# Performance work log

Hardware: AMD Instinct MI355X
Metric: run time of the kernel (lower is better)

The kernel has to match this reference:

```python
"""One inference step of a hybrid diffusion / flow-matching backbone (4 interleaved layers).

Layer i uses token mixer (i mod 2):
  0 -> bidirectional Hyena (order 2) gated long convolution via FFT
  1 -> grouped-query attention (per-head RMS-normed q/k, 2-D axial rotary on latent tokens,
       swept in 128-query blocks)
Every layer is followed by a dense SwiGLU FFN. Pre-RMSNorm + adaLN (shift, scale, gate from
SiLU(c) via a per-layer linear map) on every sub-layer; plain residual adds; one final RMSNorm.
Context tokens are an un-noised prefix processed with the SAME weights, modulated by c_ctx,
reading only context tokens. Latent tokens attend to latent + all context keys in one softmax;
the Hyena mixer treats context and latent as two separate sequences.

Inputs:
  x_prompt (BATCH, SEQ, D_MODEL)          context tokens of new requests (group i)
  x_sample (DEC_BATCH, DEC_SEQ, D_MODEL)  noisy latent tokens (group ii), grid width GRID_W
  cache_k  (DEC_BATCH, N_ATTN_LAYERS, PAST_LEN, N_KV_HEADS, HEAD_DIM)  cached context keys (normed, no rotary)
  cache_v  (DEC_BATCH, N_ATTN_LAYERS, PAST_LEN, N_KV_HEADS, HEAD_DIM)  cached context values
  c        (DEC_BATCH, D_MODEL)           conditioning vector of latent requests
  c_ctx    (D_MODEL,)                     learned constant conditioning of context tokens
  + weights
Outputs (tuple):
  y_prompt (BATCH, SEQ, D_MODEL)
  y_sample (DEC_BATCH, DEC_SEQ, D_MODEL)
  new_k    (BATCH, N_ATTN_LAYERS, SEQ, N_KV_HEADS, HEAD_DIM)
  new_v    (BATCH, N_ATTN_LAYERS, SEQ, N_KV_HEADS, HEAD_DIM)
"""
import math
import jax, jax.numpy as jnp
from jax import lax

D_MODEL = 1024
BATCH = 16
SEQ = 256
DEPTH = 4
DEC_BATCH = 4
DEC_SEQ = 1024
PAST_LEN = 512

GRID_W = 64
N_MIXERS = 2
N_HYENA_LAYERS = (DEPTH + N_MIXERS - 1) // N_MIXERS
N_ATTN_LAYERS = DEPTH // N_MIXERS
HEAD_DIM = 128
N_HEADS = D_MODEL // HEAD_DIM
N_KV_HEADS = 2
GROUP = N_HEADS // N_KV_HEADS
QKV_DIM = (N_HEADS + 2 * N_KV_HEADS) * HEAD_DIM
Q_BLOCK = 128
ROPE_THETA = 10000.0
D_FF = ((8 * D_MODEL + 3 * 256 - 1) // (3 * 256)) * 256
N_BANDS = 16
FILTER_EMB = 1 + 2 * N_BANDS
FILTER_HIDDEN = 64
DECAY_TARGET = 1e-2
FAST_DECAY_PCT = 0.3
SLOW_DECAY_PCT = 1.5
MIN_DECAY = math.log(DECAY_TARGET) / SLOW_DECAY_PCT
MAX_DECAY = math.log(DECAY_TARGET) / FAST_DECAY_PCT
EPS = 1e-6


def rmsnorm(x, g):
    x32 = x.astype(jnp.float32)
    y = x32 * lax.rsqrt(jnp.mean(x32 * x32, axis=-1, keepdims=True) + EPS)
    return (y * g.astype(jnp.float32)).astype(x.dtype)


def adaln(cond, w, b):
    m = jax.nn.silu(cond) @ w + b
    return jnp.split(m[..., None, :], 6, axis=-1)


def modulate(x, g, shift, scale):
    return rmsnorm(x, g) * (1.0 + scale) + shift


def short_conv3(z, w, b):
    zp = jnp.pad(z, ((0, 0), (1, 1), (0, 0)))
    return zp[:, :-2] * w[0] + zp[:, 1:-1] * w[1] + zp[:, 2:] * w[2] + b


def hyena_filters(L, w1, b1, freq, w2, b2, w3):
    f32 = jnp.float32
    t = jnp.arange(L, dtype=f32) / L
    bands = jnp.arange(1, N_BANDS + 1, dtype=f32)
    ang = 2.0 * math.pi * t[:, None] * bands[None, :]
    feats = jnp.concatenate([t[:, None], jnp.cos(ang), jnp.sin(ang)], axis=-1)
    freq = freq.astype(f32)
    h = jnp.sin(freq[0] * (feats @ w1.astype(f32) + b1.astype(f32)))
    h = jnp.sin(freq[1] * (h @ w2.astype(f32) + b2.astype(f32)))
    h = h @ w3.astype(f32)
    deltas = jnp.abs(jnp.linspace(MIN_DECAY, MAX_DECAY, D_MODEL, dtype=f32))
    window = jnp.exp(-t[:, None] * deltas[None, :])
    h_f = h[:, :D_MODEL] * window
    h_b = h[:, D_MODEL:] * window * (jnp.arange(L) > 0).astype(f32)[:, None]
    norm = jnp.sqrt(jnp.sum(h_f * h_f + h_b * h_b, axis=0, keepdims=True) + EPS)
    return h_f / norm, h_b / norm


def bidir_long_conv(u, h_f, h_b, bias):
    L = u.shape[1]
    n = 2 * L
    u32 = u.astype(jnp.float32)
    Hf = jnp.fft.rfft(h_f, n=n, axis=0)
    Hb = jnp.fft.rfft(h_b, n=n, axis=0)
    y_f = jnp.fft.irfft(jnp.fft.rfft(u32, n=n, axis=1) * Hf, n=n, axis=1)[:, :L]
    y_b = jnp.flip(jnp.fft.irfft(jnp.fft.rfft(jnp.flip(u32, axis=1), n=n, axis=1) * Hb, n=n, axis=1)[:, :L], axis=1)
    return (y_f + y_b + u32 * bias.astype(jnp.float32)).astype(u.dtype)


def hyena_mixer(h, w_in, conv_w, conv_b, f_w1, f_b1, f_freq, f_w2, f_b2, f_w3, bias, w_out):
    L = h.shape[1]
    z = short_conv3(h @ w_in, conv_w, conv_b)
    x0, x1, v = jnp.split(z, 3, axis=-1)
    h_f, h_b = hyena_filters(L, f_w1, f_b1, f_freq, f_w2, f_b2, f_w3)
    y = x0 * bidir_long_conv(x1 * v, h_f, h_b, bias)
    return y @ w_out


def qkv_heads(h, w_qkv, q_g, k_g):
    B, T, _ = h.shape
    qkv = h @ w_qkv
    q = qkv[..., :N_HEADS * HEAD_DIM].reshape(B, T, N_HEADS, HEAD_DIM)
    k = qkv[..., N_HEADS * HEAD_DIM:(N_HEADS + N_KV_HEADS) * HEAD_DIM].reshape(B, T, N_KV_HEADS, HEAD_DIM)
    v = qkv[..., (N_HEADS + N_KV_HEADS) * HEAD_DIM:].reshape(B, T, N_KV_HEADS, HEAD_DIM)
    return rmsnorm(q, q_g), rmsnorm(k, k_g), v


def axial_rope_tables(T):
    ROWS = T // GRID_W
    row = jnp.repeat(jnp.arange(ROWS), GRID_W).astype(jnp.float32)
    col = jnp.tile(jnp.arange(GRID_W), ROWS).astype(jnp.float32)
    half = HEAD_DIM // 2
    freqs = ROPE_THETA ** (-jnp.arange(0, half, 2, dtype=jnp.float32) / half)
    ang = jnp.concatenate([row[:, None] * freqs[None, :], col[:, None] * freqs[None, :]], axis=-1)
    return jnp.cos(ang), jnp.sin(ang)


def apply_rope(x, cos, sin):
    B, T, H, Dh = x.shape
    xr = x.astype(jnp.float32).reshape(B, T, H, Dh // 2, 2)
    a, b = xr[..., 0], xr[..., 1]
    c = cos[None, :, None, :]
    s = sin[None, :, None, :]
    out = jnp.stack([a * c - b * s, a * s + b * c], axis=-1)
    return out.reshape(B, T, H, Dh).astype(x.dtype)


def block_attention(q, k, v):
    B, Tq, _, _ = q.shape
    nblk = Tq // Q_BLOCK
    scale = HEAD_DIM ** -0.5
    qb = q.reshape(B, nblk, Q_BLOCK, N_KV_HEADS, GROUP, HEAD_DIM).swapaxes(0, 1)
    k32 = k.astype(jnp.float32)

    def one_block(qblk):
        s = jnp.einsum('bqkgd,bskd->bkgqs', qblk.astype(jnp.float32), k32) * scale
        p = jax.nn.softmax(s, axis=-1)
        return jnp.einsum('bkgqs,bskd->bqkgd', p.astype(v.dtype), v)

    o = lax.map(one_block, qb)
    return o.swapaxes(0, 1).reshape(B, Tq, N_HEADS * HEAD_DIM)


def swiglu(h, wg, wu, wd):
    return (jax.nn.silu(h @ wg) * (h @ wu)) @ wd


def setup_inputs(seed: int = 0) -> dict:
    key = jax.random.key(seed)
    ks = jax.random.split(key, 32)
    f32 = jnp.float32

    def nrm(k, shape, s):
        return jax.random.normal(k, shape, f32) * s

    D = D_MODEL
    NH, NA = N_HYENA_LAYERS, N_ATTN_LAYERS
    return {
        "x_prompt": nrm(ks[0], (BATCH, SEQ, D), 1.0),
        "x_sample": nrm(ks[1], (DEC_BATCH, DEC_SEQ, D), 1.0),
        "cache_k": nrm(ks[2], (DEC_BATCH, NA, PAST_LEN, N_KV_HEADS, HEAD_DIM), 1.0),
        "cache_v": nrm(ks[3], (DEC_BATCH, NA, PAST_LEN, N_KV_HEADS, HEAD_DIM), 1.0),
        "c": nrm(ks[4], (DEC_BATCH, D), 1.0),
        "c_ctx": nrm(ks[5], (D,), 1.0),
        "mod_w": nrm(ks[6], (DEPTH, D, 6 * D), 0.5 * D ** -0.5),
        "mod_b": nrm(ks[7], (DEPTH, 6 * D), 0.02),
        "norm_mix": 1.0 + nrm(ks[8], (DEPTH, D), 0.02),
        "norm_ffn": 1.0 + nrm(ks[9], (DEPTH, D), 0.02),
        "hy_w_in": nrm(ks[10], (NH, D, 3 * D), D ** -0.5),
        "hy_conv_w": nrm(ks[11], (NH, 3, 3 * D), 3 ** -0.5),
        "hy_conv_b": nrm(ks[12], (NH, 3 * D), 0.02),
        "hy_f_w1": nrm(ks[13], (NH, FILTER_EMB, FILTER_HIDDEN), FILTER_EMB ** -0.5),
        "hy_f_b1": nrm(ks[14], (NH, FILTER_HIDDEN), 0.02),
        "hy_f_freq": 1.0 + nrm(ks[15], (NH, 2, FILTER_HIDDEN), 0.02),
        "hy_f_w2": nrm(ks[16], (NH, FILTER_HIDDEN, FILTER_HIDDEN), FILTER_HIDDEN ** -0.5),
        "hy_f_b2": nrm(ks[17], (NH, FILTER_HIDDEN), 0.02),
        "hy_f_w3": nrm(ks[18], (NH, FILTER_HIDDEN, 2 * D), FILTER_HIDDEN ** -0.5),
        "hy_bias": nrm(ks[19], (NH, D), 0.1),
        "hy_w_out": nrm(ks[20], (NH, D, D), D ** -0.5),
        "at_w_qkv": nrm(ks[21], (NA, D, QKV_DIM), D ** -0.5),
        "at_q_norm": 1.0 + nrm(ks[22], (NA, HEAD_DIM), 0.02),
        "at_k_norm": 1.0 + nrm(ks[23], (NA, HEAD_DIM), 0.02),
        "at_w_out": nrm(ks[24], (NA, N_HEADS * HEAD_DIM, D), (N_HEADS * HEAD_DIM) ** -0.5),
        "ffn_w_gate": nrm(ks[25], (DEPTH, D, D_FF), D ** -0.5),
        "ffn_w_up": nrm(ks[26], (DEPTH, D, D_FF), D ** -0.5),
        "ffn_w_down": nrm(ks[27], (DEPTH, D_FF, D), D_FF ** -0.5),
        "final_norm": 1.0 + nrm(ks[28], (D,), 0.02),
    }


def reference(x_prompt, x_sample, cache_k, cache_v, c, c_ctx,
              mod_w, mod_b, norm_mix, norm_ffn,
              hy_w_in, hy_conv_w, hy_conv_b, hy_f_w1, hy_f_b1, hy_f_freq, hy_f_w2, hy_f_b2, hy_f_w3,
              hy_bias, hy_w_out,
              at_w_qkv, at_q_norm, at_k_norm, at_w_out,
              ffn_w_gate, ffn_w_up, ffn_w_down, final_norm):
    y_p = x_prompt
    y_s = x_sample
    cos_s, sin_s = axial_rope_tables(y_s.shape[1])
    new_k_list, new_v_list = [], []

    for i in range(DEPTH):
        sh_p, sc_p, g_p, sh2_p, sc2_p, g2_p = adaln(c_ctx, mod_w[i], mod_b[i])
        sh_s, sc_s, g_s, sh2_s, sc2_s, g2_s = adaln(c, mod_w[i], mod_b[i])
        h_p = modulate(y_p, norm_mix[i], sh_p, sc_p)
        h_s = modulate(y_s, norm_mix[i], sh_s, sc_s)
        j = i // N_MIXERS
        if i % N_MIXERS == 0:
            hy = (hy_w_in[j], hy_conv_w[j], hy_conv_b[j], hy_f_w1[j], hy_f_b1[j], hy_f_freq[j],
                  hy_f_w2[j], hy_f_b2[j], hy_f_w3[j], hy_bias[j], hy_w_out[j])
            m_p = hyena_mixer(h_p, *hy)
            m_s = hyena_mixer(h_s, *hy)
        else:
            q_p, k_p, v_p = qkv_heads(h_p, at_w_qkv[j], at_q_norm[j], at_k_norm[j])
            new_k_list.append(k_p)
            new_v_list.append(v_p)
            m_p = block_attention(q_p, k_p, v_p) @ at_w_out[j]
            q_s, k_s, v_s = qkv_heads(h_s, at_w_qkv[j], at_q_norm[j], at_k_norm[j])
            q_s = apply_rope(q_s, cos_s, sin_s)
            k_s = apply_rope(k_s, cos_s, sin_s)
            k_all = jnp.concatenate([k_s, cache_k[:, j]], axis=1)
            v_all = jnp.concatenate([v_s, cache_v[:, j]], axis=1)
            m_s = block_attention(q_s, k_all, v_all) @ at_w_out[j]
        y_p = y_p + g_p * m_p
        y_s = y_s + g_s * m_s
        f_p = modulate(y_p, norm_ffn[i], sh2_p, sc2_p)
        f_s = modulate(y_s, norm_ffn[i], sh2_s, sc2_s)
        y_p = y_p + g2_p * swiglu(f_p, ffn_w_gate[i], ffn_w_up[i], ffn_w_down[i])
        y_s = y_s + g2_s * swiglu(f_s, ffn_w_gate[i], ffn_w_up[i], ffn_w_down[i])

    y_prompt = rmsnorm(y_p, final_norm)
    y_sample = rmsnorm(y_s, final_norm)
    new_k = jnp.stack(new_k_list, axis=1)
    new_v = jnp.stack(new_v_list, axis=1)
    return (y_prompt, y_sample, new_k, new_v)
```

## Files before the change

kernel.hip:

```cpp
#include <hip/hip_runtime.h>
#include <hip/hip_cooperative_groups.h>
#include <cstdio>
#include <cstdint>
namespace cg = cooperative_groups;

typedef unsigned short bf16_t;
typedef short bf16x8 __attribute__((ext_vector_type(8)));
typedef float f32x4 __attribute__((ext_vector_type(4)));
typedef unsigned u32x4 __attribute__((ext_vector_type(4)));
typedef float f32x16 __attribute__((ext_vector_type(16)));

constexpr int D = 1024, MTOK = 8192, NPR = 4096;
constexpr int DFF = 2816, QKVD = 1536;
constexpr float EPS = 1e-6f;
constexpr float MIN_DECAY = -3.0701134573253944f, MAX_DECAY = -15.350567286626972f;

constexpr size_t MiB = 1u << 20;
constexpr size_t WS_MOD = 1 * MiB, WS_MODP = 2 * MiB, WS_FSQP = 6 * MiB, WS_RNORM = 7 * MiB, WS_FILT = 8 * MiB;
constexpr size_t WS_WIN = 28 * MiB, WS_WHO = 40 * MiB, WS_WQKV = 44 * MiB, WS_WAO = 50 * MiB, WS_WGU = 54 * MiB, WS_WDN = 98 * MiB;
constexpr size_t WS_Y = 120 * MiB, WS_XN = 152 * MiB, WS_R = 168 * MiB;
constexpr size_t WS_ZT = WS_R, WS_YG = WS_R + 48 * MiB, WS_P1 = WS_R + 64 * MiB;
constexpr size_t P1_HALF = (size_t)MTOK * D;
constexpr size_t WS_QKV = WS_R, WS_Q = WS_R + 24 * MiB, WS_KP = WS_R + 40 * MiB, WS_VP = WS_R + 42 * MiB, WS_O = WS_R + 44 * MiB;
constexpr size_t WS_H = WS_R;
constexpr size_t WS_KS = WS_R + 96 * MiB, WS_VS = WS_R + 102 * MiB, WS_FRG = WS_R + 108 * MiB, WS_END = WS_R + 130 * MiB;
constexpr size_t FRG_J = 11 * MiB / 2, FRG_L1 = (size_t)1024 * (4 * 256 + 40);
constexpr size_t FILT_J = 10 * MiB / 4;
constexpr size_t FILT_L1 = 1024 * 512;

constexpr int LDS_BYTES = 147456;

struct Params {
  const float* in[29];
  float* out;
  unsigned char* ws;
  int ph_lo, ph_hi;
};
enum { I_XP = 0, I_XS, I_CK, I_CV, I_C, I_CCTX, I_MODW, I_MODB, I_NMIX, I_NFFN, I_HWIN, I_HCW, I_HCB, I_FW1, I_FB1, I_FFREQ, I_FW2, I_FB2, I_FW3,
       I_HBIAS, I_HWOUT, I_WQKV, I_QN, I_KN, I_WAO, I_WG, I_WU, I_WD, I_FN };

__device__ __forceinline__ bf16_t f2bf(float f) { unsigned u = __float_as_uint(f); u += 0x7FFFu + ((u >> 16) & 1u); return (bf16_t)(u >> 16); }
__device__ __forceinline__ float bf2f(bf16_t b) { return __uint_as_float(((unsigned)b) << 16); }
__device__ __forceinline__ unsigned pack2(float lo, float hi) { return (unsigned)f2bf(lo) | ((unsigned)f2bf(hi) << 16); }
__device__ __forceinline__ float wave_sum(float v) {
#pragma unroll
  for (int o = 32; o >= 1; o >>= 1) v += __shfl_xor(v, o);
  return v;
}
__device__ __forceinline__ float wave_max(float v) {
#pragma unroll
  for (int o = 32; o >= 1; o >>= 1) v = fmaxf(v, __shfl_xor(v, o));
  return v;
}
__device__ __forceinline__ int tidx() { int t = threadIdx.x; asm volatile("" : "+v"(t)); return t; }
__device__ __forceinline__ int cond_of(int m) { return m < NPR ? 4 : ((m - NPR) >> 10); }
__device__ __forceinline__ float silu_f(float x) { return x / (1.f + expf(-x)); }
__device__ __forceinline__ float sin_rev(float r) { return __builtin_amdgcn_sinf(r - rintf(r)); }
__device__ __forceinline__ float cos_rev(float r) { return __builtin_amdgcn_cosf(r - rintf(r)); }
constexpr float INV_2PI = 0.15915494309189535f;

struct TileDesc { const float* src; bf16_t* dst; int K, N, k0, n0, mode; };
constexpr int H_WIN = 16 * 24, H_WHO = 16 * 8, H_WQKV = 16 * 12, H_WAO = 16 * 8, H_G = 2 * 16 * 22, H_DN = 2 * 44 * 8;
constexpr int NT_CVT_HALF = H_WIN + H_WHO + H_WQKV + H_WAO + 2 * H_G + H_DN;
__device__ __forceinline__ TileDesc cvt_decode(const Params& p, int t, int late) {
  TileDesc d;
  if (t < H_WIN) { const int l = late, r = t; d.src = p.in[I_HWIN] + (size_t)l * D * 3072; d.dst = (bf16_t*)(p.ws + WS_WIN) + (size_t)l * 3072 * D; d.K = D; d.N = 3072; d.k0 = (r / 24) * 64; d.n0 = (r % 24) * 128; d.mode = 0; return d; }
  t -= H_WIN;
  if (t < H_WHO) { const int l = late, r = t; d.src = p.in[I_HWOUT] + (size_t)l * D * D; d.dst = (bf16_t*)(p.ws + WS_WHO) + (size_t)l * D * D; d.K = D; d.N = D; d.k0 = (r / 8) * 64; d.n0 = (r % 8) * 128; d.mode = 0; return d; }
  t -= H_WHO;
  if (t < H_WQKV) { const int l = late, r = t; d.src = p.in[I_WQKV] + (size_t)l * D * QKVD; d.dst = (bf16_t*)(p.ws + WS_WQKV) + (size_t)l * QKVD * D; d.K = D; d.N = QKVD; d.k0 = (r / 12) * 64; d.n0 = (r % 12) * 128; d.mode = 0; return d; }
  t -= H_WQKV;
  if (t < H_WAO) { const int l = late, r = t; d.src = p.in[I_WAO] + (size_t)l * D * D; d.dst = (bf16_t*)(p.ws + WS_WAO) + (size_t)l * D * D; d.K = D; d.N = D; d.k0 = (r / 8) * 64; d.n0 = (r % 8) * 128; d.mode = 0; return d; }
  t -= H_WAO;
  if (t < 2 * H_G) { const int up = t >= H_G ? 1 : 0; t -= up * H_G; const int l = 2 * late + t / (16 * 22), r = t % (16 * 22);
    d.src = p.in[up ? I_WU : I_WG] + (size_t)l * D * DFF; d.dst = (bf16_t*)(p.ws + WS_WGU) + (size_t)l * 2 * DFF * D; d.K = D; d.N = DFF; d.k0 = (r / 22) * 64; d.n0 = (r % 22) * 128; d.mode = 1 + up; return d; }
  t -= 2 * H_G;
  { const int l = 2 * late + t / (44 * 8), r = t % (44 * 8); d.src = p.in[I_WD] + (size_t)l * DFF * D; d.dst = (bf16_t*)(p.ws + WS_WDN) + (size_t)l * D * DFF; d.K = DFF; d.N = D; d.k0 = (r / 8) * 64; d.n0 = (r % 8) * 128; d.mode = 0; return d; }
}
__device__ __forceinline__ void cvt_load(const TileDesc& d, int tid, f32x4 (&v)[4]) {
  const int r = tid >> 5, c4 = (tid & 31) * 4;
#pragma unroll
  for (int h = 0; h < 4; ++h) v[h] = *(const f32x4*)(d.src + (size_t)(d.k0 + r + 16 * h) * d.N + d.n0 + c4);
}
__device__ __forceinline__ void cvt_to_lds(float* tile, int tid, const f32x4 (&v)[4]) {
  const int r = tid >> 5, c4 = (tid & 31) * 4;
#pragma unroll
  for (int h = 0; h < 4; ++h) { float* q = tile + (r + 16 * h) * 129 + c4; q[0] = v[h][0]; q[1] = v[h][1]; q[2] = v[h][2]; q[3] = v[h][3]; }
}
__device__ __forceinline__ void cvt_store(const TileDesc& cur, const float* tile, int tid) {
  const int n = tid >> 2, kc = (tid & 3) * 16;
  u32x4 w0, w1;
  w0.x = pack2(tile[(kc + 0) * 129 + n], tile[(kc + 1) * 129 + n]); w0.y = pack2(tile[(kc + 2) * 129 + n], tile[(kc + 3) * 129 + n]);
  w0.z = pack2(tile[(kc + 4) * 129 + n], tile[(kc + 5) * 129 + n]); w0.w = pack2(tile[(kc + 6) * 129 + n], tile[(kc + 7) * 129 + n]);
  w1.x = pack2(tile[(kc + 8) * 129 + n], tile[(kc + 9) * 129 + n]); w1.y = pack2(tile[(kc + 10) * 129 + n], tile[(kc + 11) * 129 + n]);
  w1.z = pack2(tile[(kc + 12) * 129 + n], tile[(kc + 13) * 129 + n]); w1.w = pack2(tile[(kc + 14) * 129 + n], tile[(kc + 15) * 129 + n]);
  const int ng = cur.n0 + n;
  const int row = cur.mode == 0 ? ng : ((ng >> 7) * 256 + (ng & 127) + (cur.mode == 2 ? 128 : 0));
  bf16_t* o = cur.dst + (size_t)row * cur.K + cur.k0 + kc;
  *(u32x4*)o = w0; *(u32x4*)(o + 8) = w1;
}
__device__ void cvt_all(const Params& p, float* lds_f, int late, int start, int count, int stride) {
  const int tid = tidx();
  float* tileA = lds_f; float* tileB = lds_f + 64 * 129 + 64;
  if (count <= 0) return;
  TileDesc d0 = cvt_decode(p, start, late), d1 = d0;
  f32x4 va[4], vb[4];
  cvt_load(d0, tid, va);
  if (count > 1) { d1 = cvt_decode(p, start + stride, late); cvt_load(d1, tid, vb); }
  __syncthreads();
  for (int i = 0;; i += 2) {
    cvt_to_lds(tileA, tid, va);
    const TileDesc ca = d0;
    const bool hasA = i + 2 < count;
    if (hasA) { d0 = cvt_decode(p, start + (i + 2) * stride, late); cvt_load(d0, tid, va); }
    __syncthreads();
    cvt_store(ca, tileA, tid);
    if (i + 1 >= count) break;
    cvt_to_lds(tileB, tid, vb);
    const TileDesc cb = d1;
    const bool hasB = i + 3 < count;
    if (hasB) { d1 = cvt_decode(p, start + (i + 3) * stride, late); cvt_load(d1, tid, vb); }
    __syncthreads();
    cvt_store(cb, tileB, tid);
    if (!hasA) break;
  }
  __syncthreads();
}

constexpr int NT_MOD = 4 * 3 * 16;
__device__ void task_mod(const Params& p, int t, float* sl  ) {
  const int tid = tidx();
  const int l = t / 48, rem = t % 48, cb = rem / 16, kc = rem % 16;
  __syncthreads();
  if (tid < 320) {
    const int j = tid >> 6, k = kc * 64 + (tid & 63);
    const float x = j < 4 ? p.in[I_C][j * D + k] : p.in[I_CCTX][k];
    sl[tid] = silu_f(x);
  }
  __syncthreads();
  const int n = cb * 2048 + tid * 4;
  const float* w = p.in[I_MODW] + ((size_t)l * D + kc * 64) * 6144 + n;
  f32x4 a0 = {0.f, 0.f, 0.f, 0.f}, a1 = a0, a2 = a0, a3 = a0, a4 = a0;
#pragma unroll 8
  for (int k = 0; k < 64; ++k) {
    const f32x4 wv = *(const f32x4*)(w + (size_t)k * 6144);
    a0 += wv * sl[k]; a1 += wv * sl[64 + k]; a2 += wv * sl[128 + k]; a3 += wv * sl[192 + k]; a4 += wv * sl[256 + k];
  }
  float* o = (float*)(p.ws + WS_ZT) + ((size_t)(kc * 4 + l) * 5) * 6144 + n;
  *(f32x4*)o = a0; *(f32x4*)(o + 6144) = a1; *(f32x4*)(o + 2 * 6144) = a2; *(f32x4*)(o + 3 * 6144) = a3; *(f32x4*)(o + 4 * 6144) = a4;
}

constexpr int NT_FILT = 320;
constexpr int FL_H1 = 0, FL_H2 = 4160, FL_W1 = 8320, FL_W2 = FL_W1 + 2112, FL_W3 = FL_W2 + 4096, FL_END = FL_W3 + 16384;
__device__ void task_filt(const Params& p, int t, float* fl) {
  const int tid = tidx(), lane = tid & 63, wid = __builtin_amdgcn_readfirstlane(tid >> 6);
  const int combo = t >> 3, nchunk = t & 7;
  const int j = combo / 20, r = combo % 20;
  const int lsel = r < 4 ? 0 : 1, tchunk = r < 4 ? r : r - 4, L = lsel ? 1024 : 256;
  const int tt = lane, tpos = tchunk * 64 + tt;
  const float tn = (float)tpos / (float)L;
  float* h1 = fl + FL_H1; float* h2 = fl + FL_H2; float* w1 = fl + FL_W1; float* w2 = fl + FL_W2; float* w3 = fl + FL_W3;
  const float* b1 = p.in[I_FB1] + j * 64; const float* fr = p.in[I_FFREQ] + j * 128; const float* b2 = p.in[I_FB2] + j * 64;
  __syncthreads();
  {
    const f32x4* g1 = (const f32x4*)(p.in[I_FW1] + (size_t)j * 33 * 64); const f32x4* g2 = (const f32x4*)(p.in[I_FW2] + (size_t)j * 64 * 64);
    const float* g3 = p.in[I_FW3] + (size_t)j * 64 * 2048 + nchunk * 256;
    for (int i = tid; i < 528; i += 512) ((f32x4*)w1)[i] = g1[i];
    for (int i = tid; i < 1024; i += 512) ((f32x4*)w2)[i] = g2[i];
#pragma unroll
    for (int h = 0; h < 8; ++h) { const int i = tid + 512 * h, v = i >> 6, c4 = (i & 63) * 4; *(f32x4*)(w3 + v * 256 + c4) = *(const f32x4*)(g3 + (size_t)v * 2048 + c4); }
  }
  __syncthreads();
  const int u0 = wid * 8;
  {
    float acc[8];
#pragma unroll
    for (int uu = 0; uu < 8; ++uu) acc[uu] = tn * w1[u0 + uu];
#pragma unroll 4
    for (int b = 1; b <= 16; ++b) {
      const float rev = tn * (float)b;
      const float cs = cos_rev(rev), sn = sin_rev(rev);
#pragma unroll
      for (int uu = 0; uu < 8; ++uu) acc[uu] += cs * w1[b * 64 + u0 + uu] + sn * w1[(16 + b) * 64 + u0 + uu];
    }
#pragma unroll
    for (int uu = 0; uu < 8; ++uu) h1[tt * 65 + u0 + uu] = sin_rev(INV_2PI * (fr[u0 + uu] * (acc[uu] + b1[u0 + uu])));
  }
  __syncthreads();
  {
    float acc[8];
#pragma unroll
    for (int uu = 0; uu < 8; ++uu) acc[uu] = 0.f;
#pragma unroll 8
    for (int v = 0; v < 64; ++v) {
      const float hv = h1[tt * 65 + v];
#pragma unroll
      for (int uu = 0; uu < 8; ++uu) acc[uu] += hv * w2[v * 64 + u0 + uu];
    }
#pragma unroll
    for (int uu = 0; uu < 8; ++uu) h2[tt * 65 + u0 + uu] = sin_rev(INV_2PI * (fr[64 + u0 + uu] * (acc[uu] + b2[u0 + uu])));
  }
  __syncthreads();
  float* fsq = (float*)(p.ws + WS_FSQP) + ((size_t)((j * 2 + lsel) * 16 + tchunk)) * 2048;
  const int nb = nchunk * 256 + wid * 32;
  float acc[32];
#pragma unroll
  for (int q = 0; q < 32; ++q) acc[q] = 0.f;
#pragma unroll 4
  for (int v = 0; v < 64; ++v) {
    const float hv = h2[tt * 65 + v];
    const float* wr = w3 + v * 256 + wid * 32;
#pragma unroll
    for (int q = 0; q < 32; ++q) acc[q] += hv * wr[q];
  }
#pragma unroll
  for (int q = 0; q < 32; ++q) {
    const int n = nb + q, c = n & 1023; const bool isb = n >= 1024;
    const float delta = fabsf(MIN_DECAY + (MAX_DECAY - MIN_DECAY) * ((float)c / 1023.f));
    float val = acc[q] * __expf(-tn * delta);
    if (isb && tpos == 0) val = 0.f;
    bf16_t* rec = (bf16_t*)(p.ws + WS_FRG) + (size_t)j * FRG_J + (lsel ? FRG_L1 : 0) + (size_t)c * (4 * L + 40);
    if (isb && tpos == 0) rec[0] = 0;
    else { const int i = isb ? (L + tpos) : (L - tpos); const bf16_t bv = f2bf(val); rec[i] = bv; rec[2 * L + 40 + i - 1] = bv; }
    acc[q] = val * val;
  }
  __syncthreads();
#pragma unroll
  for (int q = 0; q < 32; ++q) h1[(wid * 32 + q) * 65 + lane] = acc[q];
  __syncthreads();
  if (tid < 256) { float s = 0.f; for (int k = 0; k < 64; ++k) s += h1[tid * 65 + ((k + tid) & 63)]; fsq[nchunk * 256 + tid] = s; }
}

__device__ void phase_p0(const Params& p, unsigned char* lds) {
  float* fl = (float*)lds;
  const int G = gridDim.x, b = blockIdx.x, tid = tidx();
  for (int t = b; t < NT_FILT + NT_MOD / 2; t += G) {
    __syncthreads();
    if (t < NT_FILT) task_filt(p, t, fl);
    else task_mod(p, t - NT_FILT, fl);
  }
  cvt_all(p, fl, 0, b, (NT_CVT_HALF - b + G - 1) / G, G);
  {
    bf16_t* KS = (bf16_t*)(p.ws + WS_KS); bf16_t* VS = (bf16_t*)(p.ws + WS_VS);
    const int n = 4 * 2 * 512 * 256;
    for (int i = b * 512 + tid; i < n; i += G * 512) {
      const int e = i & 255, pos = (i >> 8) & 511, j = (i >> 17) & 1, bb = i >> 18;
      const size_t o = ((size_t)(j * 4 + bb) * 1536 + 1024 + pos) * 256 + e;
      KS[o] = f2bf(p.in[I_CK][i]); VS[o] = f2bf(p.in[I_CV][i]);
    }
  }
}

__device__ void mod_finalize(const Params& p, int late) {
  const int G = gridDim.x, b = blockIdx.x, tid = tidx();
  float* MOD = (float*)(p.ws + WS_MOD); const float* MP = (const float*)(p.ws + WS_ZT);
  for (int i = late * (2 * 5 * 6144) + b * 512 + tid; i < (late + 1) * (2 * 5 * 6144); i += G * 512) {
    const int n = i % 6144, l = i / (5 * 6144);
    float s = p.in[I_MODB][l * 6144 + n];
#pragma unroll
    for (int kc = 0; kc < 16; ++kc) s += MP[(size_t)kc * (4 * 5 * 6144) + i];
    MOD[i] = s;
  }
}
__device__ void phase_p0b(const Params& p) {
  const int G = gridDim.x, b = blockIdx.x, tid = tidx();
  mod_finalize(p, 0);
  float* RN = (float*)(p.ws + WS_RNORM); const float* FS = (const float*)(p.ws + WS_FSQP);
  for (int i = b * 512 + tid; i < 4096; i += G * 512) {
    const int c = i & 1023, jl = i >> 10, nch = (jl & 1) ? 16 : 4;
    float s = 0.f;
    for (int ch = 0; ch < nch; ++ch) s += FS[((size_t)jl * 16 + ch) * 2048 + c] + FS[((size_t)jl * 16 + ch) * 2048 + 1024 + c];
    RN[i] = 1.f / sqrtf(s + EPS);
  }
}

__device__ void phase_nm(const Params& p, int layer, int which, bool addp) {
  const int lane = tidx() & 63, wid = tidx() >> 6;
  float* Y = (float*)(p.ws + WS_Y); const bf16_t* P1 = (const bf16_t*)(p.ws + WS_P1); bf16_t* XN = (bf16_t*)(p.ws + WS_XN);
  const float* g = p.in[which ? I_NFFN : I_NMIX] + layer * D;
  const int stride = gridDim.x * 8;
  for (int ma = blockIdx.x * 8 + wid; ma < MTOK; ma += 2 * stride) {
    const int mb = ma + stride; const bool hb = mb < MTOK;
    f32x4 v[2][4]; uint2 pa[2][4], pb[2][4];
#pragma unroll
    for (int r = 0; r < 2; ++r) {
      const int m = r == 0 ? ma : (hb ? mb : ma);
      const float* src = layer == 0 ? (m < NPR ? p.in[I_XP] + (size_t)m * D : p.in[I_XS] + (size_t)(m - NPR) * D) : Y + (size_t)m * D;
#pragma unroll
      for (int i = 0; i < 4; ++i) { v[r][i] = *(const f32x4*)(src + i * 256 + lane * 4);
        if (addp) { pa[r][i] = *(const uint2*)(P1 + (size_t)m * D + i * 256 + lane * 4); pb[r][i] = *(const uint2*)(P1 + P1_HALF + (size_t)m * D + i * 256 + lane * 4); } }
    }
#pragma unroll
    for (int r = 0; r < 2; ++r) if (r == 0 || hb) {
      const int m = r == 0 ? ma : mb;
      float ss = 0.f;
#pragma unroll
      for (int i = 0; i < 4; ++i) {
        if (addp) {
          v[r][i][0] += __uint_as_float(pa[r][i].x << 16) + __uint_as_float(pb[r][i].x << 16); v[r][i][1] += __uint_as_float(pa[r][i].x & 0xFFFF0000u) + __uint_as_float(pb[r][i].x & 0xFFFF0000u);
          v[r][i][2] += __uint_as_float(pa[r][i].y << 16) + __uint_as_float(pb[r][i].y << 16); v[r][i][3] += __uint_as_float(pa[r][i].y & 0xFFFF0000u) + __uint_as_float(pb[r][i].y & 0xFFFF0000u);
          *(f32x4*)(Y + (size_t)m * D + i * 256 + lane * 4) = v[r][i]; }
        ss += v[r][i][0] * v[r][i][0] + v[r][i][1] * v[r][i][1] + v[r][i][2] * v[r][i][2] + v[r][i][3] * v[r][i][3]; }
      ss = wave_sum(ss);
      const float rs = rsqrtf(ss * (1.f / D) + EPS);
      const float* mod = (const float*)(p.ws + WS_MOD) + (size_t)(layer * 5 + cond_of(m)) * 6144 + which * 3072;
#pragma unroll
      for (int i = 0; i < 4; ++i) {
        const int k = i * 256 + lane * 4;
        const f32x4 gg = *(const f32x4*)(g + k), sh = *(const f32x4*)(mod + k), sc = *(const f32x4*)(mod + 1024 + k);
        float o[4];
#pragma unroll
        for (int e = 0; e < 4; ++e) o[e] = (v[r][i][e] * rs * gg[e]) * (1.f + sc[e]) + sh[e];
        uint2 w; w.x = pack2(o[0], o[1]); w.y = pack2(o[2], o[3]);
        *(uint2*)(XN + (size_t)m * D + k) = w;
      }
    }
  }
}

__device__ void phase_final(const Params& p) {
  const int lane = tidx() & 63, wid = tidx() >> 6;
  const float* Y = (const float*)(p.ws + WS_Y);
  const float* g = p.in[I_FN];
  for (int m = blockIdx.x * 8 + wid; m < MTOK; m += gridDim.x * 8) {
    const float* y = Y + (size_t)m * D;
    f32x4 v[4]; float ss = 0.f;
#pragma unroll
    for (int i = 0; i < 4; ++i) { v[i] = *(const f32x4*)(y + i * 256 + lane * 4);
      { const bf16_t* P1 = (const bf16_t*)(p.ws + WS_P1); const uint2 pa = *(const uint2*)(P1 + (size_t)m * D + i * 256 + lane * 4), pb = *(const uint2*)(P1 + P1_HALF + (size_t)m * D + i * 256 + lane * 4);
        v[i][0] += __uint_as_float(pa.x << 16) + __uint_as_float(pb.x << 16); v[i][1] += __uint_as_float(pa.x & 0xFFFF0000u) + __uint_as_float(pb.x & 0xFFFF0000u);
        v[i][2] += __uint_as_float(pa.y << 16) + __uint_as_float(pb.y << 16); v[i][3] += __uint_as_float(pa.y & 0xFFFF0000u) + __uint_as_float(pb.y & 0xFFFF0000u); }
      ss += v[i][0] * v[i][0] + v[i][1] * v[i][1] + v[i][2] * v[i][2] + v[i][3] * v[i][3]; }
    ss = wave_sum(ss);
    const float r = rsqrtf(ss * (1.f / D) + EPS);
#pragma unroll
    for (int i = 0; i < 4; ++i) {
      const int k = i * 256 + lane * 4;
      const f32x4 gg = *(const f32x4*)(g + k);
      f32x4 o; o[0] = v[i][0] * r * gg[0]; o[1] = v[i][1] * r * gg[1]; o[2] = v[i][2] * r * gg[2]; o[3] = v[i][3] * r * gg[3];
      *(f32x4*)(p.out + (size_t)m * D + k) = o;
    }
  }
}


namespace pg8 {
#define PG8_LAS __attribute__((address_space(3)))
constexpr int BM = 256, BK = 64, HALF = 128, HTB = HALF * BK * 2, STAGE_BYTES = 8 * HTB, NXCD = 8, WGM = 8;
__host__ __device__ __forceinline__ int lds_byte(int r, int c) { const int st = (r >> 4) * 2 + (c >> 5), rr = r & 15, cc = c & 31, ob = rr * 64 + cc * 2; return st * 1024 + (ob ^ (((ob >> 9) & 1) << 5)); }
__host__ __device__ __forceinline__ void stage_rc(int b, int& R, int& C) { const int st = b / 1024, sb = b % 1024, swz = sb ^ (((sb >> 9) & 1) << 5); R = (st >> 1) * 16 + swz / 64; C = (st & 1) * 32 + (swz % 64) / 2; }
__host__ __device__ __forceinline__ int perm32(int rho) { const int n = rho >> 4, i = rho & 15; return 8 * (i >> 2) + 4 * n + (i & 3); }
struct Unit { int pm, pn, ks; };
struct Gemm { const bf16_t* A; const bf16_t* Bt; int M, N, K, ld; };
struct StaticOrder {
    int nM, nN, nwg, G, c, KS;
    __device__ void init(int M, int N, int KS_, int G_, int c_) { nM = M / BM; KS = KS_; nN = (N / BM) * KS_; nwg = nM * nN; G = G_; c = c_; }
    __device__ bool next(int i, Unit& u) const {
        const long L = (long)i * G + c; if (L >= nwg) return false;
        int wgid = (int)L; { const int q = nwg / NXCD, r = nwg % NXCD, xcd = wgid % NXCD, off = wgid / NXCD; wgid = (xcd < r ? xcd * (q + 1) : r * (q + 1) + (xcd - r) * q) + off; }
        const int nig = WGM * nN, gid = wgid / nig, fm = gid * WGM, gsz = (nM - fm) < WGM ? (nM - fm) : WGM;
        u.pm = fm + ((wgid % nig) % gsz); const int pn2 = (wgid % nig) / gsz; u.pn = pn2 / KS; u.ks = pn2 % KS; return true;
    }
    __device__ __forceinline__ void a_ready(const Unit&) const {}
    __device__ __forceinline__ void done(const Unit&) const {}
};
__device__ __forceinline__ unsigned cvt_pk_bf16(float lo, float hi) { unsigned r; asm volatile("v_cvt_pk_bf16_f32 %0, %1, %2" : "=v"(r) : "v"(lo), "v"(hi)); return r; }
struct EpiBf16 {
    static constexpr bool PERM = true, AFTER_DRAIN = false;
    bf16_t* O; int ldc;
    __device__ __forceinline__ void operator()(const f32x4 (&acc)[2][2][4][2], const Unit& u, int wr, int wc, int fr, int fq) const {
        const int row0 = u.pm * BM + wr * 64 + fr, col0 = u.pn * BM + wc * 32 + 8 * fq;
#pragma unroll
        for (int ai = 0; ai < 2; ++ai)
#pragma unroll
            for (int m = 0; m < 4; ++m) { bf16_t* rowp = O + (size_t)(row0 + ai * HALF + m * 16) * ldc + col0;
#pragma unroll
                for (int bj = 0; bj < 2; ++bj) { const f32x4 v0 = acc[ai][bj][m][0], v1 = acc[ai][bj][m][1];
                    u32x4 w; w.x = cvt_pk_bf16(v0[0], v0[1]); w.y = cvt_pk_bf16(v0[2], v0[3]); w.z = cvt_pk_bf16(v1[0], v1[1]); w.w = cvt_pk_bf16(v1[2], v1[3]);
                    *(u32x4*)(rowp + bj * HALF) = w; } }
    }
};
struct EpiSwiglu {
    static constexpr bool PERM = true, AFTER_DRAIN = false;
    bf16_t* H;
    __device__ __forceinline__ void operator()(const f32x4 (&acc)[2][2][4][2], const Unit& u, int wr, int wc, int fr, int fq) const {
        const int row0 = u.pm * BM + wr * 64 + fr, col0 = u.pn * HALF + wc * 32 + 8 * fq;
#pragma unroll
        for (int ai = 0; ai < 2; ++ai)
#pragma unroll
            for (int m = 0; m < 4; ++m) {
                float h[8];
#pragma unroll
                for (int n = 0; n < 2; ++n)
#pragma unroll
                    for (int e = 0; e < 4; ++e) { const float gv = acc[ai][0][m][n][e], uv = acc[ai][1][m][n][e]; h[4 * n + e] = gv * __builtin_amdgcn_rcpf(1.f + __expf(-gv)) * uv; }
                u32x4 w; w.x = cvt_pk_bf16(h[0], h[1]); w.y = cvt_pk_bf16(h[2], h[3]); w.z = cvt_pk_bf16(h[4], h[5]); w.w = cvt_pk_bf16(h[6], h[7]);
                *(u32x4*)(H + (size_t)(row0 + ai * HALF + m * 16) * DFF + col0) = w; }
    }
};
struct EpiGate {
    static constexpr bool PERM = true, AFTER_DRAIN = false;
    bf16_t* P; const float* gate;
    __device__ __forceinline__ void operator()(const f32x4 (&acc)[2][2][4][2], const Unit& u, int wr, int wc, int fr, int fq) const {
        const int row0 = u.pm * BM + wr * 64 + fr, col0 = u.pn * BM + wc * 32 + 8 * fq;
        bf16_t* const dstb = P + (size_t)u.ks * P1_HALF;
#pragma unroll
        for (int ai = 0; ai < 2; ++ai)
#pragma unroll
            for (int m = 0; m < 4; ++m) { const int row = row0 + ai * HALF + m * 16; const float* gp = gate + cond_of(row) * 6144 + col0; bf16_t* rowp = dstb + (size_t)row * D + col0;
#pragma unroll
                for (int bj = 0; bj < 2; ++bj) { const f32x4 v0 = acc[ai][bj][m][0] * *(const f32x4*)(gp + bj * HALF), v1 = acc[ai][bj][m][1] * *(const f32x4*)(gp + bj * HALF + 4);
                    u32x4 w; w.x = cvt_pk_bf16(v0[0], v0[1]); w.y = cvt_pk_bf16(v0[2], v0[3]); w.z = cvt_pk_bf16(v1[0], v1[1]); w.w = cvt_pk_bf16(v1[2], v1[3]);
                    *(u32x4*)(rowp + bj * HALF) = w; } }
    }
};
template <class Epi, class Sched, bool ALIGN_EPI = false, bool SP2 = false>
__device__ __forceinline__ void gemm_phase(PG8_LAS unsigned char* lds, const Gemm g, const Sched& S, const Epi& E) {
    int tid_ = tidx();
    const int tid = tid_, wid = __builtin_amdgcn_readfirstlane(tid >> 6), lane = tid & 63, wr = wid >> 2, wc = wid & 3, fr = lane & 15, fq = lane >> 4;
    const int K = g.ld, nt = g.K / BK;
    unsigned voffA[2], voffB[2];
#pragma unroll
    for (int i = 0; i < 2; ++i) { int R, C; stage_rc(tid * 16 + i * 8192, R, C); const int Rb = Epi::PERM ? ((R & ~31) + perm32(R & 31)) : R;
        voffA[i] = (unsigned)(R * K + C) * 2u; voffB[i] = (unsigned)(Rb * K + C) * 2u; }
    const size_t kstep = (size_t)(BK * 2);
    const size_t hstep = (size_t)HALF * K * 2;
    const size_t tstep = 2 * hstep;
    const unsigned ldsw = (unsigned)wid * 1024u;
    const int aoff = lds_byte(wr * 64 + fr, fq * 8), boff = lds_byte(wc * 32 + fr, fq * 8);
#define PG8_SA(b, h) (((b) * 2 + (h)) * HTB)
#define PG8_SB(b, h) ((4 + (b) * 2 + (h)) * HTB)
#define PG8_STAGE(bufoff, gbase, voff) do { _Pragma("unroll") for (int _i = 0; _i < 2; ++_i) \
        __builtin_amdgcn_global_load_lds((const unsigned*)((const char*)(gbase) + (voff)[_i]), (PG8_LAS unsigned*)(lds + (bufoff) + ldsw + _i * 8192), 16, 0, 0); } while (0)
#define PG8_LDA(dst, b, h) do { _Pragma("unroll") for (int m = 0; m < 4; ++m) _Pragma("unroll") for (int k = 0; k < 2; ++k) dst[m][k] = *(const PG8_LAS bf16x8*)(lds + PG8_SA(b, h) + aoff + m * 2048 + k * 1024); } while (0)
#define PG8_LDB(dst, b, h) do { _Pragma("unroll") for (int n = 0; n < 2; ++n) _Pragma("unroll") for (int k = 0; k < 2; ++k) dst[n][k] = *(const PG8_LAS bf16x8*)(lds + PG8_SB(b, h) + boff + n * 2048 + k * 1024); } while (0)
#define PG8_MMA(ai, bj, At, Bt) do { __builtin_amdgcn_s_setprio(1); _Pragma("unroll") for (int m = 0; m < 4; ++m) _Pragma("unroll") for (int n = 0; n < 2; ++n) _Pragma("unroll") for (int k = 0; k < 2; ++k) \
        acc[ai][bj][m][n] = __builtin_amdgcn_mfma_f32_16x16x32_bf16(Bt[n][k], At[m][k], acc[ai][bj][m][n], 0, 0, 0); __builtin_amdgcn_s_setprio(0); } while (0)
#define PG8_WAIT_V(n) asm volatile("s_waitcnt vmcnt(" #n ")" ::: "memory")
#define PG8_WAIT_L(n) asm volatile("s_waitcnt lgkmcnt(" #n ")" ::: "memory")
#define PG8_BAR __builtin_amdgcn_s_barrier()
#define PG8_SCHED __builtin_amdgcn_sched_barrier(0)
    Unit cur, nxt; int ui = 0;
    if (!S.next(0, cur)) return;
    f32x4 acc[2][2][4][2];
#pragma unroll
    for (int a = 0; a < 2; ++a)
#pragma unroll
        for (int b = 0; b < 2; ++b)
#pragma unroll
            for (int m = 0; m < 4; ++m)
#pragma unroll
                for (int n = 0; n < 2; ++n) acc[a][b][m][n] = (f32x4){0.f, 0.f, 0.f, 0.f};
    bf16x8 At[4][2], B0[2][2], B1[2][2];
    const size_t ksb = (size_t)g.K * 2; const char* cA = (const char*)g.A + (size_t)cur.pm * tstep + cur.ks * ksb; const char* cB = (const char*)g.Bt + (size_t)cur.pn * tstep + cur.ks * ksb;
    S.a_ready(cur);
    if constexpr (SP2) {
        PG8_STAGE(PG8_SB(0, 0), cB, voffB); PG8_STAGE(PG8_SB(0, 1), cB + hstep, voffB); PG8_STAGE(PG8_SA(0, 0), cA, voffA); PG8_STAGE(PG8_SA(0, 1), cA + hstep, voffA);
        if (wr == 1) PG8_BAR;
        PG8_WAIT_V(2); PG8_BAR;
        PG8_STAGE(PG8_SB(1, 0), cB + kstep, voffB); PG8_STAGE(PG8_SA(1, 0), cA + kstep, voffA); PG8_STAGE(PG8_SB(1, 1), cB + hstep + kstep, voffB);
        PG8_WAIT_V(6); PG8_BAR;
    } else {
        PG8_STAGE(PG8_SB(0, 0), cB, voffB); PG8_STAGE(PG8_SA(0, 0), cA, voffA); PG8_STAGE(PG8_SB(0, 1), cB + hstep, voffB); PG8_STAGE(PG8_SA(0, 1), cA + hstep, voffA);
        if (wr == 1) PG8_BAR;
        PG8_WAIT_V(4); PG8_BAR;
        PG8_STAGE(PG8_SB(1, 0), cB + kstep, voffB); PG8_STAGE(PG8_SA(1, 0), cA + kstep, voffA); PG8_STAGE(PG8_SB(1, 1), cB + hstep + kstep, voffB);
        PG8_WAIT_V(6); PG8_BAR;
    }
    for (;;) {
        const bool has_next = S.next(ui + 1, nxt);
        const char* nA = has_next ? (const char*)g.A + (size_t)nxt.pm * tstep + nxt.ks * ksb : cA; const char* nB = has_next ? (const char*)g.Bt + (size_t)nxt.pn * tstep + nxt.ks * ksb : cB;
        for (int t = 0; t < nt; t += 2) {
            const bool last = (t == nt - 2);
            const char* a1 = cA + (size_t)(t + 1) * kstep;
            const char* a2 = last ? nA : cA + (size_t)(t + 2) * kstep; const char* b2 = last ? nB : cB + (size_t)(t + 2) * kstep;
            const char* a3 = a2 + kstep; const char* b3 = b2 + kstep;
            if (last && has_next) S.a_ready(nxt);
            if constexpr (SP2) {
            PG8_LDB(B0, 0, 0); PG8_LDB(B1, 0, 1); PG8_SCHED; PG8_LDA(At, 0, 0); PG8_STAGE(PG8_SA(1, 1), a1 + hstep, voffA);
            PG8_WAIT_V(8); PG8_WAIT_L(0); PG8_BAR; PG8_MMA(0, 0, At, B0); PG8_MMA(0, 1, At, B1); PG8_BAR; PG8_SCHED;
            PG8_LDA(At, 0, 1); PG8_STAGE(PG8_SB(0, 0), b2, voffB); PG8_STAGE(PG8_SB(0, 1), b2 + hstep, voffB); PG8_STAGE(PG8_SA(0, 0), a2, voffA);
            PG8_WAIT_V(8); PG8_WAIT_L(0); PG8_BAR; PG8_MMA(1, 0, At, B0); PG8_MMA(1, 1, At, B1); PG8_BAR; PG8_SCHED;
            PG8_LDB(B0, 1, 0); PG8_LDB(B1, 1, 1); PG8_SCHED; PG8_LDA(At, 1, 0); PG8_STAGE(PG8_SA(0, 1), a2 + hstep, voffA);
            PG8_WAIT_V(8); PG8_WAIT_L(0); PG8_BAR; PG8_MMA(0, 0, At, B0); PG8_MMA(0, 1, At, B1); PG8_BAR; PG8_SCHED;
            PG8_LDA(At, 1, 1); PG8_STAGE(PG8_SB(1, 0), b3, voffB); PG8_STAGE(PG8_SB(1, 1), b3 + hstep, voffB); PG8_STAGE(PG8_SA(1, 0), a3, voffA);
            PG8_WAIT_V(8); PG8_WAIT_L(0); PG8_BAR; PG8_MMA(1, 0, At, B0); PG8_MMA(1, 1, At, B1); PG8_BAR; PG8_SCHED;
            } else {
            PG8_LDB(B0, 0, 0); PG8_SCHED; PG8_LDA(At, 0, 0); PG8_STAGE(PG8_SA(1, 1), a1 + hstep, voffA);
            PG8_WAIT_L(8); PG8_BAR; PG8_WAIT_L(0); PG8_MMA(0, 0, At, B0); PG8_BAR; PG8_SCHED;
            PG8_LDB(B1, 0, 1); PG8_STAGE(PG8_SB(0, 0), b2, voffB);
            PG8_BAR; PG8_WAIT_L(0); PG8_MMA(0, 1, At, B1); PG8_BAR;
            PG8_LDA(At, 0, 1); PG8_STAGE(PG8_SA(0, 0), a2, voffA);
            PG8_BAR; PG8_WAIT_L(0); PG8_MMA(1, 0, At, B0); PG8_BAR; PG8_SCHED;
            PG8_STAGE(PG8_SB(0, 1), b2 + hstep, voffB);
            PG8_WAIT_V(6); PG8_BAR; PG8_MMA(1, 1, At, B1); PG8_BAR;
            PG8_LDB(B0, 1, 0); PG8_SCHED; PG8_LDA(At, 1, 0); PG8_STAGE(PG8_SA(0, 1), a2 + hstep, voffA);
            PG8_WAIT_L(8); PG8_BAR; PG8_WAIT_L(0); PG8_MMA(0, 0, At, B0); PG8_BAR; PG8_SCHED;
            PG8_LDB(B1, 1, 1); PG8_STAGE(PG8_SB(1, 0), b3, voffB);
            PG8_BAR; PG8_WAIT_L(0); PG8_MMA(0, 1, At, B1); PG8_BAR;
            PG8_LDA(At, 1, 1); PG8_STAGE(PG8_SA(1, 0), a3, voffA);
            PG8_BAR; PG8_WAIT_L(0); PG8_MMA(1, 0, At, B0); PG8_BAR; PG8_SCHED;
            PG8_STAGE(PG8_SB(1, 1), b3 + hstep, voffB);
            PG8_WAIT_V(6); PG8_BAR; PG8_MMA(1, 1, At, B1); PG8_BAR;
            }
        }
        if constexpr (ALIGN_EPI) { if (wr == 0) PG8_BAR; }
        if constexpr (!Epi::AFTER_DRAIN) { E(acc, cur, wr, wc, fr, fq); S.done(cur); }
        if (!has_next) break;
#pragma unroll
        for (int a = 0; a < 2; ++a)
#pragma unroll
            for (int b = 0; b < 2; ++b)
#pragma unroll
                for (int m = 0; m < 4; ++m)
#pragma unroll
                    for (int n = 0; n < 2; ++n) acc[a][b][m][n] = (f32x4){0.f, 0.f, 0.f, 0.f};
        cur = nxt; cA = nA; cB = nB; ++ui;
        if constexpr (ALIGN_EPI) { if (wr == 1) PG8_BAR; }
    }
    PG8_WAIT_V(0);
    if constexpr (!ALIGN_EPI) { if (wr == 0) PG8_BAR; }
    PG8_BAR;
    if constexpr (Epi::AFTER_DRAIN) { E.fused(acc, cur, wr, wc, fr, fq, lds, wid, lane); S.done(cur); }
#undef PG8_SA
#undef PG8_SB
#undef PG8_STAGE
#undef PG8_LDA
#undef PG8_LDB
#undef PG8_MMA
#undef PG8_WAIT_V
#undef PG8_WAIT_L
#undef PG8_BAR
#undef PG8_SCHED
}
}

template <class Epi>
__device__ __forceinline__ void gemm_run(unsigned char* lds, const bf16_t* A, const bf16_t* Bt, int M, int N, int Ktot, int KS, const Epi& E) {
    pg8::StaticOrder S; S.init(M, N, KS, (int)gridDim.x, (int)blockIdx.x);
    pg8::Gemm g; g.A = A; g.Bt = Bt; g.M = M; g.N = N; g.K = Ktot / KS; g.ld = Ktot;
    __syncthreads();
    pg8::gemm_phase<Epi, pg8::StaticOrder, true, true>((PG8_LAS unsigned char*)lds, g, S, E);
    __syncthreads();
}


#define LDSP __attribute__((address_space(3)))
constexpr int LC_FR = 0, LC_U = 66176, LC_X0 = LC_U + 20480, LC_S = LC_X0 + 20480, LC_Z = LC_S + 17408;
__device__ void phase_lc(const Params& p, int j, unsigned char* lds_) {
  LDSP unsigned char* lds = (LDSP unsigned char*)lds_;
  const int tid = tidx(), lane = tid & 63, wid = tid >> 6, n = lane & 31, hi = lane >> 5;
  const bf16_t* ZT = (const bf16_t*)(p.ws + WS_ZT); bf16_t* YG = (bf16_t*)(p.ws + WS_YG);
  const float* cw = p.in[I_HCW] + (size_t)j * 3 * 3072; const float* cb = p.in[I_HCB] + (size_t)j * 3072;
  for (int q = blockIdx.x; q < 1024; q += gridDim.x) {
    const int lsel = q < 512 ? 1 : 0, qq = q & 511, cg = qq >> 2, tb = (lsel ? 4 : 0) + (qq & 3);
    const int L = lsel ? 1024 : 256, P = L >> 5, REC = 4 * L + 40, c0 = cg * 8;
    const size_t m0 = (size_t)tb * 1024;
    __syncthreads();
    {
      const u32x4* src = (const u32x4*)((const bf16_t*)(p.ws + WS_FRG) + (size_t)j * FRG_J + (lsel ? FRG_L1 : 0) + (size_t)c0 * REC);
      LDSP u32x4* dst = (LDSP u32x4*)(lds + LC_FR);
      for (int i = tid; i < REC; i += 512) dst[i] = src[i];
    }
    for (int task = tid; task < 1024; task += 512) {
      const int ch = task >> 7, tok0 = (task & 127) * 8;
      const bool first = (tok0 & (L - 1)) == 0, last = ((tok0 + 8) & (L - 1)) == 0;
      float sc[3][8];
#pragma unroll
      for (int part = 0; part < 3; ++part) {
        const int chn = part * 1024 + c0 + ch;
        const bf16_t* z = ZT + (size_t)chn * MTOK + m0 + tok0;
        const u32x4 w = *(const u32x4*)z;
        float zv[10];
        zv[0] = first ? 0.f : bf2f(z[-1]); zv[9] = last ? 0.f : bf2f(z[8]);
        zv[1] = __uint_as_float(w.x << 16); zv[2] = __uint_as_float(w.x & 0xFFFF0000u); zv[3] = __uint_as_float(w.y << 16); zv[4] = __uint_as_float(w.y & 0xFFFF0000u);
        zv[5] = __uint_as_float(w.z << 16); zv[6] = __uint_as_float(w.z & 0xFFFF0000u); zv[7] = __uint_as_float(w.w << 16); zv[8] = __uint_as_float(w.w & 0xFFFF0000u);
        const float w0 = cw[chn], w1 = cw[3072 + chn], w2 = cw[2 * 3072 + chn], bb = cb[chn];
#pragma unroll
        for (int i = 0; i < 8; ++i) sc[part][i] = zv[i] * w0 + zv[i + 1] * w1 + zv[i + 2] * w2 + bb;
      }
      u32x4 xo, uo;
      xo.x = pack2(sc[0][0], sc[0][1]); xo.y = pack2(sc[0][2], sc[0][3]); xo.z = pack2(sc[0][4], sc[0][5]); xo.w = pack2(sc[0][6], sc[0][7]);
      uo.x = pack2(sc[1][0] * sc[2][0], sc[1][1] * sc[2][1]); uo.y = pack2(sc[1][2] * sc[2][2], sc[1][3] * sc[2][3]);
      uo.z = pack2(sc[1][4] * sc[2][4], sc[1][5] * sc[2][5]); uo.w = pack2(sc[1][6] * sc[2][6], sc[1][7] * sc[2][7]);
      const int po = (ch * 1280 + tok0 + 8 * (tok0 >> 5)) * 2;
      *(LDSP u32x4*)(lds + LC_U + po) = uo; *(LDSP u32x4*)(lds + LC_X0 + po) = xo;
    }
    if (tid < 4) ((LDSP unsigned*)(lds + LC_Z))[tid] = 0u;
    __syncthreads();
    f32x16 acc;
#pragma unroll
    for (int r = 0; r < 16; ++r) acc[r] = 0.f;
    {
      const int par = n & 1;
      LDSP const unsigned char* fa = lds + LC_FR + wid * (REC * 2) + (par ? (2 * L + 40) * 2 : 0) + 2 * (L - n - par + 8 * hi);
      LDSP const unsigned char* ub = lds + LC_U + wid * 2560 + (40 * n + 8 * hi) * 2;
      const int ti = n & (P - 1);
#define LC_LOAD(s_, AW, BF) do { const int dl_ = ((s_) >> 1) - (P - 1), ks_ = (s_) & 1; \
        LDSP const volatile unsigned* ap_ = (LDSP const volatile unsigned*)(fa + 2 * (-32 * dl_ + 16 * ks_)); \
        AW.x = ap_[0]; AW.y = ap_[1]; AW.z = ap_[2]; AW.w = ap_[3]; \
        LDSP const unsigned char* bp_ = ((unsigned)(ti - dl_) < (unsigned)P) ? (ub + (-40 * dl_ + 16 * ks_) * 2) : (lds + LC_Z); \
        BF = *(LDSP const volatile bf16x8*)bp_; } while (0)
      const int nsteps = 2 * (2 * P - 1);
      u32x4 a0, a1; bf16x8 b0, b1;
      LC_LOAD(0, a0, b0);
      for (int s2 = 0; s2 < nsteps; s2 += 2) {
        LC_LOAD(s2 + 1, a1, b1);
        acc = __builtin_amdgcn_mfma_f32_32x32x16_bf16(__builtin_bit_cast(bf16x8, a0), b0, acc, 0, 0, 0);
        if (s2 + 2 < nsteps) LC_LOAD(s2 + 2, a0, b0);
        acc = __builtin_amdgcn_mfma_f32_32x32x16_bf16(__builtin_bit_cast(bf16x8, a1), b1, acc, 0, 0, 0);
      }
#undef LC_LOAD
    }
    {
      const float rn = ((const float*)(p.ws + WS_RNORM))[(j * 2 + lsel) * 1024 + c0 + wid], bs = p.in[I_HBIAS][j * D + c0 + wid];
      LDSP const bf16_t* uu = (LDSP const bf16_t*)(lds + LC_U) + wid * 1280 + 40 * n;
      LDSP const bf16_t* xx = (LDSP const bf16_t*)(lds + LC_X0) + wid * 1280 + 40 * n;
      LDSP bf16_t* so = (LDSP bf16_t*)(lds + LC_S) + wid * 1088 + 34 * n;
#pragma unroll
      for (int r = 0; r < 16; ++r) {
        const int row = (r & 3) + 8 * (r >> 2) + 4 * hi;
        const float y = acc[r] * rn + bf2f(uu[row]) * bs;
        so[row] = f2bf(bf2f(xx[row]) * y);
      }
    }
    __syncthreads();
    for (int tok = tid; tok < 1024; tok += 512) {
      LDSP const bf16_t* so = (LDSP const bf16_t*)(lds + LC_S) + tok + 2 * (tok >> 5);
      u32x4 w;
      w.x = (unsigned)so[0] | ((unsigned)so[1088] << 16); w.y = (unsigned)so[2 * 1088] | ((unsigned)so[3 * 1088] << 16);
      w.z = (unsigned)so[4 * 1088] | ((unsigned)so[5 * 1088] << 16); w.w = (unsigned)so[6 * 1088] | ((unsigned)so[7 * 1088] << 16);
      *(u32x4*)(YG + (m0 + tok) * D + c0) = w;
    }
  }
  __syncthreads();
}

__device__ void phase_qkvpost(const Params& p, int j) {
  const int lane = tidx() & 63, wid = tidx() >> 6;
  const unsigned* QKV = (const unsigned*)(p.ws + WS_QKV);
  unsigned* Q = (unsigned*)(p.ws + WS_Q); unsigned* KP = (unsigned*)(p.ws + WS_KP); unsigned* VP = (unsigned*)(p.ws + WS_VP);
  unsigned* KS = (unsigned*)(p.ws + WS_KS) + (size_t)j * 4 * 1536 * 128; unsigned* VS = (unsigned*)(p.ws + WS_VS) + (size_t)j * 4 * 1536 * 128;
  const float* qn = p.in[I_QN] + j * 128; const float* kn = p.in[I_KN] + j * 128;
  float* newk = p.out + (size_t)2 * NPR * D; float* newv = newk + (size_t)16 * 2 * 256 * 256;
  const float qg0 = qn[2 * lane], qg1 = qn[2 * lane + 1], kg0 = kn[2 * lane], kg1 = kn[2 * lane + 1];
  const float freq = exp2f(-(float)(lane & 31) * 0.41524101186092029f);
  for (int m = blockIdx.x * 8 + wid; m < MTOK; m += gridDim.x * 8) {
    const bool smp = m >= NPR;
    float cs = 1.f, sn = 0.f;
    if (smp) { const int t = (m - NPR) & 1023; const float pos = (float)(lane < 32 ? (t >> 6) : (t & 63)); const float rev = (pos * freq) * INV_2PI; cs = cos_rev(rev); sn = sin_rev(rev); }
#pragma unroll
    for (int s = 0; s < 12; ++s) {
      const unsigned raw = QKV[(size_t)m * 768 + s * 64 + lane];
      float x0 = __uint_as_float(raw << 16), x1 = __uint_as_float(raw & 0xFFFF0000u);
      if (s < 10) {
        const float ss = wave_sum(x0 * x0 + x1 * x1);
        const float r = rsqrtf(ss * (1.f / 128.f) + EPS);
        x0 = x0 * r * (s < 8 ? qg0 : kg0); x1 = x1 * r * (s < 8 ? qg1 : kg1);
        if (smp) { const float a = x0, b = x1; x0 = a * cs - b * sn; x1 = a * sn + b * cs; }
      }
      const unsigned w = pack2(x0, x1);
      if (s < 8) Q[(size_t)m * 512 + s * 64 + lane] = w;
      else {
        const int kv = (s - 8) & 1; const bool isk = s < 10;
        if (!smp) {
          (isk ? KP : VP)[(size_t)m * 128 + kv * 64 + lane] = w;
          const int b = m >> 8, t = m & 255;
          float* o = (isk ? newk : newv) + ((((size_t)b * 2 + j) * 256 + t) * 2 + kv) * 128 + 2 * lane;
          o[0] = x0; o[1] = x1;
        } else {
          const int b = (m - NPR) >> 10, t = (m - NPR) & 1023;
          (isk ? KS : VS)[((size_t)b * 1536 + t) * 128 + kv * 64 + lane] = w;
        }
      }
    }
  }
}


namespace att {
typedef unsigned short bf16;
constexpr int   D = 128, NW = 8, QBLK = 32, KVBLK = 64;
constexpr float SCALE = 0.088388347648318440f;
constexpr float THR = 8.f;
constexpr int SDEPTH = 2;
constexpr int LDQ = 1024, LDK = 256, LDO = 1024;
constexpr size_t SHM_V = KVBLK * D * 2, SHM_K = KVBLK * D * 2, SHM_ATTN = 2 * SHM_V + 2 * SHM_K + NW * 64 * 4;

using s16x4  = __attribute__((ext_vector_type(4))) short;
using f32x16 = __attribute__((ext_vector_type(16))) float;
using f32x8  = __attribute__((ext_vector_type(8))) float;

#define KSWZ(row, colB) ((row) * 256 + ((colB) ^ (((row) & 7) << 4)))
#define SBAR() __builtin_amdgcn_sched_barrier(0)
__device__ __forceinline__ int crow(int r, int hi) { return (r & 3) + 8 * (r >> 2) + 4 * hi; }
__device__ __forceinline__ unsigned cvtpk(float lo, float hi) {
  unsigned r; asm volatile("v_cvt_pk_bf16_f32 %0, %1, %2" : "=v"(r) : "v"(lo), "v"(hi)); return r;
}
template <typename TIn> struct Stage;
template <> struct Stage<bf16>  { using T = bf16x8;
  __device__ static __forceinline__ T ld8(const bf16* p) { return *reinterpret_cast<const bf16x8*>(p); }
  __device__ static __forceinline__ bf16x8 tobf(T x) { return x; } };
template <> struct Stage<float> { using T = f32x8;
  __device__ static __forceinline__ T ld8(const float* p) { return *reinterpret_cast<const f32x8*>(p); }
  __device__ static __forceinline__ bf16x8 tobf(T x) {
    u32x4 w = {cvtpk(x[0], x[1]), cvtpk(x[2], x[3]), cvtpk(x[4], x[5]), cvtpk(x[6], x[7])}; return *reinterpret_cast<bf16x8*>(&w); } };

__device__ __forceinline__ void partialSM(f32x16& p0, f32x16& p1, float& m_reg, float& mn, float& alpha) {
  constexpr float C = SCALE * 1.4426950408889634f;
  float pmax = p0[0]; for (int r = 1; r < 16; ++r) pmax = fmaxf(pmax, p0[r]); for (int r = 0; r < 16; ++r) pmax = fmaxf(pmax, p1[r]);
  { auto rr = __builtin_amdgcn_permlane32_swap(__float_as_uint(pmax), __float_as_uint(pmax), false, false);
    pmax = fmaxf(__uint_as_float(rr[0]), __uint_as_float(rr[1])); }
  if (__builtin_expect(__all(pmax - m_reg <= THR / SCALE), 1)) { mn = m_reg; alpha = 1.f; }
  else { mn = fmaxf(m_reg, pmax); alpha = __builtin_amdgcn_exp2f((m_reg - mn) * C); m_reg = mn; }
  float mnC = -mn * C;
  for (int r = 0; r < 16; ++r) p0[r] = fmaf(p0[r], C, mnC); for (int r = 0; r < 16; ++r) p1[r] = fmaf(p1[r], C, mnC);
  for (int r = 0; r < 16; ++r) p0[r] = __builtin_amdgcn_exp2f(p0[r]);
}
__device__ __forceinline__ void finishSM(f32x16& p0, f32x16& p1, float alpha, float& l_reg, bf16x8& pa0, bf16x8& pa1, bf16x8& pa2, bf16x8& pa3) {
  for (int r = 0; r < 16; ++r) p1[r] = __builtin_amdgcn_exp2f(p1[r]);
  float ps = 0; for (int r = 0; r < 16; ++r) ps += p0[r]; for (int r = 0; r < 16; ++r) ps += p1[r];
  { auto rr = __builtin_amdgcn_permlane32_swap(__float_as_uint(ps), __float_as_uint(ps), false, false);
    ps = __uint_as_float(rr[0]) + __uint_as_float(rr[1]); }
  l_reg = l_reg * alpha + ps;
#define PK4(P, BASE, OUT) do { unsigned a0 = cvtpk(P[BASE + 0], P[BASE + 1]), a1 = cvtpk(P[BASE + 2], P[BASE + 3]);   \
    unsigned b0 = cvtpk(P[BASE + 4], P[BASE + 5]), b1 = cvtpk(P[BASE + 6], P[BASE + 7]);                              \
    auto r0 = __builtin_amdgcn_permlane32_swap(a0, b0, false, false); auto r1 = __builtin_amdgcn_permlane32_swap(a1, b1, false, false); \
    u32x4 w = {r0[0], r1[0], r0[1], r1[1]}; OUT = *reinterpret_cast<bf16x8*>(&w); } while (0)
  PK4(p0, 0, pa0); PK4(p0, 8, pa1); PK4(p1, 0, pa2); PK4(p1, 8, pa3);
#undef PK4
}
__device__ __forceinline__ void qkt(f32x16& p0, f32x16& p1, const bf16* Ks, const bf16x8* qr, int r32, int hi) {
  p0 = f32x16{}; p1 = f32x16{};
  for (int d0 = 0; d0 < 8; ++d0) { int cb = (d0 * 16 + hi * 8) * 2;
    bf16x8 b0 = *reinterpret_cast<const bf16x8*>((const char*)Ks + KSWZ(r32, cb));
    bf16x8 b1 = *reinterpret_cast<const bf16x8*>((const char*)Ks + KSWZ(32 + r32, cb));
    p0 = __builtin_amdgcn_mfma_f32_32x32x16_bf16(b0, qr[d0], p0, 0, 0, 0);
    p1 = __builtin_amdgcn_mfma_f32_32x32x16_bf16(b1, qr[d0], p1, 0, 0, 0); }
}
__device__ __forceinline__ int v_st(int k, int c) { const int kk = (k & ~0xC) | ((k & 4) << 1) | ((k & 8) >> 1); return ((kk >> 3) * 4 + (c >> 5)) * 512 + ((kk & 7) * 32 + (c & 31)) * 2; }
__device__ __forceinline__ int v_rd_base(int lane) { return ((lane & 3) << 3) | (((lane >> 2) & 3) << 6) | (((lane >> 4) & 1) << 5) | (((lane >> 5) & 1) << 8); }
constexpr int v_rd_off(int d0, int ks, int half) { return d0 * 512 + ks * 4096 + half * 2048; }
template <int OFF> __device__ __forceinline__ s16x4 tr_read(int vb) {
  s16x4 r; asm volatile("ds_read_b64_tr_b16 %0, %1 offset:%2" : "=&v"(r) : "v"(vb), "i"(OFF) : "memory"); return r;
}
template <int D0> __device__ __forceinline__ void pv_one(f32x16& od, int vb, bf16x8 pa0, bf16x8 pa1, bf16x8 pa2, bf16x8 pa3) {
  const s16x4 l0 = tr_read<v_rd_off(D0, 0, 0)>(vb), h0 = tr_read<v_rd_off(D0, 0, 1)>(vb), l1 = tr_read<v_rd_off(D0, 1, 0)>(vb), h1 = tr_read<v_rd_off(D0, 1, 1)>(vb);
  const s16x4 l2 = tr_read<v_rd_off(D0, 2, 0)>(vb), h2 = tr_read<v_rd_off(D0, 2, 1)>(vb), l3 = tr_read<v_rd_off(D0, 3, 0)>(vb), h3 = tr_read<v_rd_off(D0, 3, 1)>(vb);
  asm volatile("s_waitcnt lgkmcnt(0)" ::: "memory"); SBAR();
#define PK(L, H) (bf16x8){L[0], L[1], L[2], L[3], H[0], H[1], H[2], H[3]}
  od = __builtin_amdgcn_mfma_f32_32x32x16_bf16(pa0, PK(l0, h0), od, 0, 0, 0);
  od = __builtin_amdgcn_mfma_f32_32x32x16_bf16(pa1, PK(l1, h1), od, 0, 0, 0);
  od = __builtin_amdgcn_mfma_f32_32x32x16_bf16(pa2, PK(l2, h2), od, 0, 0, 0);
  od = __builtin_amdgcn_mfma_f32_32x32x16_bf16(pa3, PK(l3, h3), od, 0, 0, 0);
#undef PK
}
__device__ __forceinline__ void pv_d0(f32x16* o, int vb, bf16x8 pa0, bf16x8 pa1, bf16x8 pa2, bf16x8 pa3) {
  pv_one<0>(o[0], vb, pa0, pa1, pa2, pa3); pv_one<1>(o[1], vb, pa0, pa1, pa2, pa3); pv_one<2>(o[2], vb, pa0, pa1, pa2, pa3); pv_one<3>(o[3], vb, pa0, pa1, pa2, pa3);
}

template <typename TQ>
__device__ __forceinline__ void attn_dense_body(const TQ* __restrict__ Qb, const bf16* __restrict__ Kh, const bf16* __restrict__ Vh,
                                                bf16* __restrict__ Ob, int seq, char* lds) {
  using St = Stage<bf16>; using SQ = Stage<TQ>;
  const int tid = tidx(), wid = tid >> 6, lane = tid & 63, r32 = lane & 31, hi = lane >> 5;
  bf16* V_lds = (bf16*)lds; bf16* K_lds = (bf16*)(lds + 2 * SHM_V);
  float* ws = (float*)(lds + 2 * SHM_V + 2 * SHM_K) + wid * 64; float* li_l = ws; float* al_l = ws + 32;
  float m_reg = -1e30f, l_reg = 0; f32x16 o[4] = {}; bf16x8 qr[8];
  const TQ* Qw = Qb + (long)(wid * QBLK + r32) * LDQ + hi * 8;
#pragma unroll
  for (int d0 = 0; d0 < 8; ++d0) qr[d0] = SQ::tobf(SQ::ld8(Qw + d0 * 16));
  const int sr = tid >> 4, sc = (tid & 15) * 8, vst0 = v_st(sr, sc), vst1 = v_st(32 + sr, sc);
  const int vb0 = (int)(uintptr_t)V_lds + v_rd_base(lane);
  struct { typename St::T vs0, vs1, ks0, ks1; } sr_[SDEPTH];
#define SLOAD(i, k0) do { sr_[i].vs0 = St::ld8(&Vh[(long)((k0) + sr) * LDK + sc]); sr_[i].vs1 = St::ld8(&Vh[(long)((k0) + 32 + sr) * LDK + sc]); \
    sr_[i].ks0 = St::ld8(&Kh[(long)((k0) + sr) * LDK + sc]); sr_[i].ks1 = St::ld8(&Kh[(long)((k0) + 32 + sr) * LDK + sc]); } while (0)
#define SWRITE(b, i) do { *(bf16x8*)((char*)V_lds + (b) * SHM_V + vst0) = St::tobf(sr_[i].vs0);          \
    *(bf16x8*)((char*)V_lds + (b) * SHM_V + vst1) = St::tobf(sr_[i].vs1); int kc = sc * 2;               \
    *(bf16x8*)((char*)K_lds + (b) * SHM_K + KSWZ(sr, kc)) = St::tobf(sr_[i].ks0);                       \
    *(bf16x8*)((char*)K_lds + (b) * SHM_K + KSWZ(32 + sr, kc)) = St::tobf(sr_[i].ks1); } while (0)
#define SWAIT() do { if constexpr (SDEPTH == 2) asm volatile("s_waitcnt vmcnt(4)" ::: "memory"); else asm volatile("s_waitcnt vmcnt(0)" ::: "memory"); } while (0)
#define RESC(a) do { if (__any((a) < 1.f)) { if (hi == 0) al_l[r32] = (a); asm volatile("s_waitcnt lgkmcnt(0)" ::: "memory"); \
    for (int d = 0; d < 4; ++d) for (int r = 0; r < 16; ++r) o[d][r] *= al_l[crow(r, hi)]; } } while (0)
  f32x16 pA0, pA1, pB0, pB1; float mnA, mnB, alA, alB; bf16x8 pa0, pa1, pa2, pa3; const int NT = seq / KVBLK;
  constexpr int SE = 0, SO = SDEPTH - 1;
  SLOAD(SE, 0); asm volatile("s_waitcnt vmcnt(0)" ::: "memory"); SWRITE(0, SE); __syncthreads();
  qkt(pA0, pA1, K_lds, qr, r32, hi); partialSM(pA0, pA1, m_reg, mnA, alA);
  SLOAD(SO, KVBLK); if constexpr (SDEPTH == 2) { if (2 < NT) SLOAD(SE, 2 * KVBLK); }
  SWAIT(); SWRITE(1, SO); __syncthreads();
  for (int j = 1; j + 1 < NT; j += 2) {
    SBAR(); qkt(pB0, pB1, (bf16*)((char*)K_lds + SHM_K), qr, r32, hi);
    finishSM(pA0, pA1, alA, l_reg, pa0, pa1, pa2, pa3); SBAR();
    SLOAD(SO, (j + SDEPTH) * KVBLK); SBAR();
    pv_d0(o, vb0, pa0, pa1, pa2, pa3); partialSM(pB0, pB1, m_reg, mnB, alB);
    __syncthreads(); SWAIT(); SWRITE(0, SE);
    RESC(alB); __syncthreads();
    SBAR(); qkt(pA0, pA1, K_lds, qr, r32, hi);
    finishSM(pB0, pB1, alB, l_reg, pa0, pa1, pa2, pa3); SBAR();
    if (SDEPTH == 1 || j + 3 < NT) SLOAD(SE, (j + 1 + SDEPTH) * KVBLK); SBAR();
    pv_d0(o, vb0 + (int)SHM_V, pa0, pa1, pa2, pa3); partialSM(pA0, pA1, m_reg, mnA, alA);
    __syncthreads(); SWAIT(); SWRITE(1, SO);
    RESC(alA); __syncthreads();
  }
  SBAR(); qkt(pB0, pB1, (bf16*)((char*)K_lds + SHM_K), qr, r32, hi);
  finishSM(pA0, pA1, alA, l_reg, pa0, pa1, pa2, pa3); SBAR();
  pv_d0(o, vb0, pa0, pa1, pa2, pa3); partialSM(pB0, pB1, m_reg, mnB, alB);
  __syncthreads(); RESC(alB);
  finishSM(pB0, pB1, alB, l_reg, pa0, pa1, pa2, pa3); SBAR();
  pv_d0(o, vb0 + (int)SHM_V, pa0, pa1, pa2, pa3);
  if (hi == 0) li_l[r32] = l_reg; asm volatile("s_waitcnt lgkmcnt(0)" ::: "memory");
  float rli[16];
#pragma unroll
  for (int r = 0; r < 16; ++r) rli[r] = __builtin_amdgcn_rcpf(li_l[crow(r, hi)]);
  bf16* Ow = Ob + (long)(wid * QBLK) * LDO;
#pragma unroll
  for (int r = 0; r < 16; ++r) { int orow = crow(r, hi);
    for (int d0 = 0; d0 < 4; ++d0) Ow[(long)orow * LDO + d0 * 32 + r32] = f2bf(o[d0][r] * rli[r]); }
#undef SLOAD
#undef SWRITE
#undef SWAIT
#undef RESC
}
}

__device__ void phase_att(const Params& p, int j, unsigned char* lds) {
  const bf16_t* Q = (const bf16_t*)(p.ws + WS_Q); bf16_t* O = (bf16_t*)(p.ws + WS_O);
  const bf16_t* KP = (const bf16_t*)(p.ws + WS_KP); const bf16_t* VP = (const bf16_t*)(p.ws + WS_VP);
  const bf16_t* KS = (const bf16_t*)(p.ws + WS_KS) + (size_t)j * 4 * 1536 * 256; const bf16_t* VS = (const bf16_t*)(p.ws + WS_VS) + (size_t)j * 4 * 1536 * 256;
  for (int u = blockIdx.x; u < 256; u += gridDim.x) {
    __syncthreads();
    if (u < 128) {
      const int qb = u & 3, h = (u >> 2) & 7, b = u >> 5, kv = h >> 2;
      const size_t row0 = (size_t)NPR + b * 1024 + qb * 256, kb = ((size_t)b * 1536) * 256 + kv * 128;
      att::attn_dense_body<att::bf16>(Q + row0 * D + h * 128, KS + kb, VS + kb, O + row0 * D + h * 128, 1536, (char*)lds);
    } else {
      const int h = (u - 128) & 7, b = (u - 128) >> 3, kv = h >> 2;
      const size_t row0 = (size_t)b * 256, kb = row0 * 256 + kv * 128;
      att::attn_dense_body<att::bf16>(Q + row0 * D + h * 128, KP + kb, VP + kb, O + row0 * D + h * 128, 256, (char*)lds);
    }
  }
  __syncthreads();
  if (j == 0) {
    for (int w = (int)((blockIdx.x + gridDim.x - (128 % gridDim.x)) % gridDim.x); w < 128; w += gridDim.x) {
      if (w < 96) { task_mod(p, 96 + w, (float*)lds); __syncthreads(); cvt_all(p, (float*)lds, 1, w * 20, 20, 1); }
      else cvt_all(p, (float*)lds, 1, 1920 + (w - 96) * 32, 32, 1);
    }
    __syncthreads();
  }
}

#define XB_TMO      128
#define XB_XCNT(j)  (256  + 64 * (j))
#define XB_XSUB(j)  (1280 + 64 * (j))
#define XB_XGEN(j)  (2304 + 64 * (j))
#define XB_TOP      3328
#define XB_TOPGEN   3392
#define XCD_BAR_WORDS 3456
#define XB_SPIN_CAP (1u << 18)
#define LAS __attribute__((address_space(3)))

__device__ __forceinline__ unsigned xb_ld(unsigned* p)              { return __hip_atomic_load(p, __ATOMIC_RELAXED, __HIP_MEMORY_SCOPE_AGENT); }
__device__ __forceinline__ unsigned xb_add(unsigned* p, unsigned v) { return __hip_atomic_fetch_add(p, v, __ATOMIC_RELAXED, __HIP_MEMORY_SCOPE_AGENT); }
__device__ __forceinline__ unsigned xb_xcc_id() { return (unsigned)__builtin_amdgcn_s_getreg((3 << 11) | 20) & 0xFu; }
#define XB_SPIN(cond, bar) do { unsigned _sp = 0; while (cond) { __builtin_amdgcn_s_sleep(1); \
    if ((++_sp & 255u) == 0u) { if (xb_ld(&(bar)[XB_TMO])) break; if (_sp > XB_SPIN_CAP) { atomicAdd(&(bar)[XB_TMO], 1u); break; } } } } while (0)

struct XcdBarrier {
    unsigned* bar; unsigned x;
    volatile LAS unsigned* st;
};

__device__ __forceinline__ XcdBarrier xcd_barrier_post(unsigned* bar, volatile LAS unsigned* st) {
    XcdBarrier b; b.bar = bar; b.x = xb_xcc_id(); b.st = st;
    if (threadIdx.x == 0) (void)xb_add(&bar[XB_XCNT(b.x)], 1u);
    return b;
}
__device__ __forceinline__ void xcd_barrier_complete(unsigned* bar, unsigned x, unsigned& nloc, unsigned& nx) {
    const unsigned G = gridDim.x * gridDim.y * gridDim.z;
    unsigned sum, cnt, mine, sp = 0u;
    for (;;) {
        sum = 0u; cnt = 0u; mine = 0u;
#pragma unroll
        for (unsigned j = 0; j < 16; ++j) { const unsigned c = xb_ld(&bar[XB_XCNT(j)]); sum += c; cnt += (c > 0u) ? 1u : 0u; mine = (j == x) ? c : mine; }
        if (sum == G) break;
        __builtin_amdgcn_s_sleep(1);
        if ((++sp & 255u) == 0u) { if (xb_ld(&bar[XB_TMO])) break; if (sp > XB_SPIN_CAP) { atomicAdd(&bar[XB_TMO], 1u); break; } }
    }
    nloc = mine > 0u ? mine : 1u; nx = cnt > 0u ? cnt : 1u;
}

__device__ __forceinline__ void xcd_barrier(const XcdBarrier& b) {
    asm volatile("s_waitcnt vmcnt(0)" ::: "memory");
    __syncthreads();
    if (threadIdx.x == 0) {
        unsigned* bar = b.bar;
        __builtin_amdgcn_s_waitcnt(0);
        unsigned nloc = b.st[0], nx = b.st[1];
        if (nloc == 0u) { xcd_barrier_complete(bar, b.x, nloc, nx); b.st[0] = nloc; b.st[1] = nx; }
        const unsigned old = xb_add(&bar[XB_XSUB(b.x)], 1u);
        const unsigned gen = old / nloc;
        if (old + 1u == (gen + 1u) * nloc) {
            __builtin_amdgcn_fence(__ATOMIC_RELEASE, "agent");
            asm volatile("s_waitcnt vmcnt(0)" ::: "memory");
            const unsigned og = xb_add(&bar[XB_TOP], 1u);
            const unsigned tg = og / nx;
            if (og + 1u == (tg + 1u) * nx) xb_add(&bar[XB_TOPGEN], 1u);
            else XB_SPIN(xb_ld(&bar[XB_TOPGEN]) == tg, bar);
            __builtin_amdgcn_fence(__ATOMIC_ACQUIRE, "agent");
            xb_add(&bar[XB_XGEN(b.x)], 1u);
            asm volatile("s_waitcnt vmcnt(0)" ::: "memory");
        } else {
            XB_SPIN(xb_ld(&bar[XB_XGEN(b.x)]) == gen, bar);
            __builtin_amdgcn_fence(__ATOMIC_ACQUIRE, "agent");
            asm volatile("s_waitcnt vmcnt(0)" ::: "memory");
        }
    }
    __syncthreads();
}

__global__ void __launch_bounds__(512, 2) mega(Params p) {
  extern __shared__ __attribute__((aligned(16))) unsigned char lds[];
  cg::grid_group grid = cg::this_grid();
  volatile LAS unsigned* xst = (volatile LAS unsigned*)((LAS unsigned char*)lds + (LDS_BYTES - 16));
  if (threadIdx.x < 4) xst[threadIdx.x] = 0u;
  __syncthreads();
  const XcdBarrier xbar = xcd_barrier_post((unsigned*)p.ws, xst);
#define XN ((bf16_t*)(p.ws + WS_XN))
#define MOD ((const float*)(p.ws + WS_MOD))
#define RUN(stmt) do { int lv = l; asm volatile("" : "+s"(lv)); const int jv = lv >> 1; (void)jv; stmt; xcd_barrier(xbar); } while (0)
  phase_p0(p, lds);
  grid.sync();
  phase_p0b(p);
  xcd_barrier(xbar);
#pragma unroll 1
  for (int l = 0; l < 4; ++l) {
    RUN(phase_nm(p, lv, 0, lv > 0));
    if ((l & 1) == 0) {
      RUN(gemm_run(lds, (const bf16_t*)(p.ws + WS_WIN) + (size_t)jv * 3072 * D, XN, 3072, MTOK, D, 1, pg8::EpiBf16{(bf16_t*)(p.ws + WS_ZT), MTOK}));
      RUN(phase_lc(p, jv, lds));
      RUN(gemm_run(lds, (const bf16_t*)(p.ws + WS_YG), (const bf16_t*)(p.ws + WS_WHO) + (size_t)jv * D * D, MTOK, D, D, 2, pg8::EpiGate{(bf16_t*)(p.ws + WS_P1), MOD + (size_t)lv * 5 * 6144 + 2048}));
    } else {
      RUN(gemm_run(lds, XN, (const bf16_t*)(p.ws + WS_WQKV) + (size_t)jv * QKVD * D, MTOK, QKVD, D, 1, pg8::EpiBf16{(bf16_t*)(p.ws + WS_QKV), QKVD}));
      RUN(phase_qkvpost(p, jv));
      RUN(phase_att(p, jv, lds));
      RUN(gemm_run(lds, (const bf16_t*)(p.ws + WS_O), (const bf16_t*)(p.ws + WS_WAO) + (size_t)jv * D * D, MTOK, D, D, 2, pg8::EpiGate{(bf16_t*)(p.ws + WS_P1), MOD + (size_t)lv * 5 * 6144 + 2048}));
    }
    RUN({ phase_nm(p, lv, 1, true); if (lv == 1) mod_finalize(p, 1); });
    RUN(gemm_run(lds, XN, (const bf16_t*)(p.ws + WS_WGU) + (size_t)lv * 2 * DFF * D, MTOK, 2 * DFF, D, 1, pg8::EpiSwiglu{(bf16_t*)(p.ws + WS_H)}));
    RUN(gemm_run(lds, (const bf16_t*)(p.ws + WS_H), (const bf16_t*)(p.ws + WS_WDN) + (size_t)lv * D * DFF, MTOK, D, DFF, 2, pg8::EpiGate{(bf16_t*)(p.ws + WS_P1), MOD + (size_t)lv * 5 * 6144 + 5 * 1024}));
  }
  phase_final(p);
#undef RUN
#undef XN
#undef MOD
}
constexpr int N_PHASES = 2 + 2 * 7 + 2 * 8 + 1;


extern "C" void kernel_launch(void* const* d_in, const int* in_sizes, int n_in, void* d_out, int out_size, void* d_ws, size_t ws_size, hipStream_t stream) {
  static int grid = 0;
  if (grid == 0) {
    if (n_in != 29 || ws_size < WS_END) { fprintf(stderr, "kernel_launch: n_in %d ws %zu (need 29, >= %zu)\n", n_in, ws_size, (size_t)WS_END); grid = -1; return; }
    int dev = 0, cus = 0, per_cu = 0;
    hipGetDevice(&dev);
    hipDeviceGetAttribute(&cus, hipDeviceAttributeMultiprocessorCount, dev);
    if (hipFuncSetAttribute((const void*)mega, hipFuncAttributeMaxDynamicSharedMemorySize, LDS_BYTES) != hipSuccess) { fprintf(stderr, "kernel_launch: hipFuncSetAttribute failed\n"); grid = -1; return; }
    hipOccupancyMaxActiveBlocksPerMultiprocessor(&per_cu, (const void*)mega, 512, LDS_BYTES);
    if (per_cu < 1) { fprintf(stderr, "kernel_launch: occupancy query says %d blocks per CU\n", per_cu); per_cu = 1; }
    grid = cus * per_cu;
  }
  if (grid < 0) return;
  Params p{};
  for (int i = 0; i < 29; ++i) p.in[i] = (const float*)d_in[i];
  p.out = (float*)d_out; p.ws = (unsigned char*)d_ws;

  if (hipMemsetAsync(d_ws, 0, 16384, stream) != hipSuccess) { fprintf(stderr, "kernel_launch: memset of the barrier words failed\n"); return; }
  void* args[] = {&p};
  hipError_t e = hipLaunchCooperativeKernel((const void*)mega, dim3(grid), dim3(512), args, LDS_BYTES, stream);
  if (e != hipSuccess) fprintf(stderr, "cooperative launch failed: %s (grid %d)\n", hipGetErrorString(e), grid);

}
```

Measured before the change: 1.516 ms.

## Move late mod GEMM into QKV idle blocks, prefetch long-conv units, read params from kernarg

Kernel parameters are now read through a constant-address-space kernarg pointer instead of a by-value struct, which should cut scalar register pressure and spills. The long-convolution phase prefetches the filter and z inputs for the next work unit into registers while it computes the current one. The second half of the modulation GEMM moves out of the attention phase and into blocks left idle during the layer-1 QKV GEMM, writing to a separate buffer, so the attention phase only does the weight conversion with a more even split of 23 tiles per worker. The grid.sync after phase 0 becomes conditional on ph_lo and is replaced by the XCD barrier, which risks an ordering problem if the XCD barrier is not a full grid barrier.

```diff
diff --git a/kernel.hip b/kernel.hip
--- a/kernel.hip
+++ b/kernel.hip
@@ -36,6 +36,7 @@
   unsigned char* ws;
   int ph_lo, ph_hi;
 };
+typedef const __attribute__((address_space(4))) Params* KP;
 enum { I_XP = 0, I_XS, I_CK, I_CV, I_C, I_CCTX, I_MODW, I_MODB, I_NMIX, I_NFFN, I_HWIN, I_HCW, I_HCB, I_FW1, I_FB1, I_FFREQ, I_FW2, I_FB2, I_FW3,
        I_HBIAS, I_HWOUT, I_WQKV, I_QN, I_KN, I_WAO, I_WG, I_WU, I_WD, I_FN };
 
@@ -62,20 +63,20 @@
 struct TileDesc { const float* src; bf16_t* dst; int K, N, k0, n0, mode; };
 constexpr int H_WIN = 16 * 24, H_WHO = 16 * 8, H_WQKV = 16 * 12, H_WAO = 16 * 8, H_G = 2 * 16 * 22, H_DN = 2 * 44 * 8;
 constexpr int NT_CVT_HALF = H_WIN + H_WHO + H_WQKV + H_WAO + 2 * H_G + H_DN;
-__device__ __forceinline__ TileDesc cvt_decode(const Params& p, int t, int late) {
+__device__ __forceinline__ TileDesc cvt_decode(KP p, int t, int late) {
   TileDesc d;
-  if (t < H_WIN) { const int l = late, r = t; d.src = p.in[I_HWIN] + (size_t)l * D * 3072; d.dst = (bf16_t*)(p.ws + WS_WIN) + (size_t)l * 3072 * D; d.K = D; d.N = 3072; d.k0 = (r / 24) * 64; d.n0 = (r % 24) * 128; d.mode = 0; return d; }
+  if (t < H_WIN) { const int l = late, r = t; d.src = p->in[I_HWIN] + (size_t)l * D * 3072; d.dst = (bf16_t*)(p->ws + WS_WIN) + (size_t)l * 3072 * D; d.K = D; d.N = 3072; d.k0 = (r / 24) * 64; d.n0 = (r % 24) * 128; d.mode = 0; return d; }
   t -= H_WIN;
-  if (t < H_WHO) { const int l = late, r = t; d.src = p.in[I_HWOUT] + (size_t)l * D * D; d.dst = (bf16_t*)(p.ws + WS_WHO) + (size_t)l * D * D; d.K = D; d.N = D; d.k0 = (r / 8) * 64; d.n0 = (r % 8) * 128; d.mode = 0; return d; }
+  if (t < H_WHO) { const int l = late, r = t; d.src = p->in[I_HWOUT] + (size_t)l * D * D; d.dst = (bf16_t*)(p->ws + WS_WHO) + (size_t)l * D * D; d.K = D; d.N = D; d.k0 = (r / 8) * 64; d.n0 = (r % 8) * 128; d.mode = 0; return d; }
   t -= H_WHO;
-  if (t < H_WQKV) { const int l = late, r = t; d.src = p.in[I_WQKV] + (size_t)l * D * QKVD; d.dst = (bf16_t*)(p.ws + WS_WQKV) + (size_t)l * QKVD * D; d.K = D; d.N = QKVD; d.k0 = (r / 12) * 64; d.n0 = (r % 12) * 128; d.mode = 0; return d; }
+  if (t < H_WQKV) { const int l = late, r = t; d.src = p->in[I_WQKV] + (size_t)l * D * QKVD; d.dst = (bf16_t*)(p->ws + WS_WQKV) + (size_t)l * QKVD * D; d.K = D; d.N = QKVD; d.k0 = (r / 12) * 64; d.n0 = (r % 12) * 128; d.mode = 0; return d; }
   t -= H_WQKV;
-  if (t < H_WAO) { const int l = late, r = t; d.src = p.in[I_WAO] + (size_t)l * D * D; d.dst = (bf16_t*)(p.ws + WS_WAO) + (size_t)l * D * D; d.K = D; d.N = D; d.k0 = (r / 8) * 64; d.n0 = (r % 8) * 128; d.mode = 0; return d; }
+  if (t < H_WAO) { const int l = late, r = t; d.src = p->in[I_WAO] + (size_t)l * D * D; d.dst = (bf16_t*)(p->ws + WS_WAO) + (size_t)l * D * D; d.K = D; d.N = D; d.k0 = (r / 8) * 64; d.n0 = (r % 8) * 128; d.mode = 0; return d; }
   t -= H_WAO;
   if (t < 2 * H_G) { const int up = t >= H_G ? 1 : 0; t -= up * H_G; const int l = 2 * late + t / (16 * 22), r = t % (16 * 22);
-    d.src = p.in[up ? I_WU : I_WG] + (size_t)l * D * DFF; d.dst = (bf16_t*)(p.ws + WS_WGU) + (size_t)l * 2 * DFF * D; d.K = D; d.N = DFF; d.k0 = (r / 22) * 64; d.n0 = (r % 22) * 128; d.mode = 1 + up; return d; }
+    d.src = p->in[up ? I_WU : I_WG] + (size_t)l * D * DFF; d.dst = (bf16_t*)(p->ws + WS_WGU) + (size_t)l * 2 * DFF * D; d.K = D; d.N = DFF; d.k0 = (r / 22) * 64; d.n0 = (r % 22) * 128; d.mode = 1 + up; return d; }
   t -= 2 * H_G;
-  { const int l = 2 * late + t / (44 * 8), r = t % (44 * 8); d.src = p.in[I_WD] + (size_t)l * DFF * D; d.dst = (bf16_t*)(p.ws + WS_WDN) + (size_t)l * D * DFF; d.K = DFF; d.N = D; d.k0 = (r / 8) * 64; d.n0 = (r % 8) * 128; d.mode = 0; return d; }
+  { const int l = 2 * late + t / (44 * 8), r = t % (44 * 8); d.src = p->in[I_WD] + (size_t)l * DFF * D; d.dst = (bf16_t*)(p->ws + WS_WDN) + (size_t)l * D * DFF; d.K = DFF; d.N = D; d.k0 = (r / 8) * 64; d.n0 = (r % 8) * 128; d.mode = 0; return d; }
 }
 __device__ __forceinline__ void cvt_load(const TileDesc& d, int tid, f32x4 (&v)[4]) {
   const int r = tid >> 5, c4 = (tid & 31) * 4;
@@ -99,7 +100,7 @@
   bf16_t* o = cur.dst + (size_t)row * cur.K + cur.k0 + kc;
   *(u32x4*)o = w0; *(u32x4*)(o + 8) = w1;
 }
-__device__ void cvt_all(const Params& p, float* lds_f, int late, int start, int count, int stride) {
+__device__ void cvt_all(KP p, float* lds_f, int late, int start, int count, int stride) {
   const int tid = tidx();
   float* tileA = lds_f; float* tileB = lds_f + 64 * 129 + 64;
   if (count <= 0) return;
@@ -128,31 +129,31 @@
 }
 
 constexpr int NT_MOD = 4 * 3 * 16;
-__device__ void task_mod(const Params& p, int t, float* sl  ) {
+__device__ void task_mod(KP p, int t, float* sl  , float* modp) {
   const int tid = tidx();
   const int l = t / 48, rem = t % 48, cb = rem / 16, kc = rem % 16;
   __syncthreads();
   if (tid < 320) {
     const int j = tid >> 6, k = kc * 64 + (tid & 63);
-    const float x = j < 4 ? p.in[I_C][j * D + k] : p.in[I_CCTX][k];
+    const float x = j < 4 ? p->in[I_C][j * D + k] : p->in[I_CCTX][k];
     sl[tid] = silu_f(x);
   }
   __syncthreads();
   const int n = cb * 2048 + tid * 4;
-  const float* w = p.in[I_MODW] + ((size_t)l * D + kc * 64) * 6144 + n;
+  const float* w = p->in[I_MODW] + ((size_t)l * D + kc * 64) * 6144 + n;
   f32x4 a0 = {0.f, 0.f, 0.f, 0.f}, a1 = a0, a2 = a0, a3 = a0, a4 = a0;
 #pragma unroll 8
   for (int k = 0; k < 64; ++k) {
     const f32x4 wv = *(const f32x4*)(w + (size_t)k * 6144);
     a0 += wv * sl[k]; a1 += wv * sl[64 + k]; a2 += wv * sl[128 + k]; a3 += wv * sl[192 + k]; a4 += wv * sl[256 + k];
   }
-  float* o = (float*)(p.ws + WS_ZT) + ((size_t)(kc * 4 + l) * 5) * 6144 + n;
+  float* o = modp + ((size_t)(kc * 4 + l) * 5) * 6144 + n;
   *(f32x4*)o = a0; *(f32x4*)(o + 6144) = a1; *(f32x4*)(o + 2 * 6144) = a2; *(f32x4*)(o + 3 * 6144) = a3; *(f32x4*)(o + 4 * 6144) = a4;
 }
 
 constexpr int NT_FILT = 320;
 constexpr int FL_H1 = 0, FL_H2 = 4160, FL_W1 = 8320, FL_W2 = FL_W1 + 2112, FL_W3 = FL_W2 + 4096, FL_END = FL_W3 + 16384;
-__device__ void task_filt(const Params& p, int t, float* fl) {
+__device__ void task_filt(KP p, int t, float* fl) {
   const int tid = tidx(), lane = tid & 63, wid = __builtin_amdgcn_readfirstlane(tid >> 6);
   const int combo = t >> 3, nchunk = t & 7;
   const int j = combo / 20, r = combo % 20;
@@ -160,11 +161,11 @@
   const int tt = lane, tpos = tchunk * 64 + tt;
   const float tn = (float)tpos / (float)L;
   float* h1 = fl + FL_H1; float* h2 = fl + FL_H2; float* w1 = fl + FL_W1; float* w2 = fl + FL_W2; float* w3 = fl + FL_W3;
-  const float* b1 = p.in[I_FB1] + j * 64; const float* fr = p.in[I_FFREQ] + j * 128; const float* b2 = p.in[I_FB2] + j * 64;
+  const float* b1 = p->in[I_FB1] + j * 64; const float* fr = p->in[I_FFREQ] + j * 128; const float* b2 = p->in[I_FB2] + j * 64;
   __syncthreads();
   {
-    const f32x4* g1 = (const f32x4*)(p.in[I_FW1] + (size_t)j * 33 * 64); const f32x4* g2 = (const f32x4*)(p.in[I_FW2] + (size_t)j * 64 * 64);
-    const float* g3 = p.in[I_FW3] + (size_t)j * 64 * 2048 + nchunk * 256;
+    const f32x4* g1 = (const f32x4*)(p->in[I_FW1] + (size_t)j * 33 * 64); const f32x4* g2 = (const f32x4*)(p->in[I_FW2] + (size_t)j * 64 * 64);
+    const float* g3 = p->in[I_FW3] + (size_t)j * 64 * 2048 + nchunk * 256;
     for (int i = tid; i < 528; i += 512) ((f32x4*)w1)[i] = g1[i];
     for (int i = tid; i < 1024; i += 512) ((f32x4*)w2)[i] = g2[i];
 #pragma unroll
@@ -201,7 +202,7 @@
     for (int uu = 0; uu < 8; ++uu) h2[tt * 65 + u0 + uu] = sin_rev(INV_2PI * (fr[64 + u0 + uu] * (acc[uu] + b2[u0 + uu])));
   }
   __syncthreads();
-  float* fsq = (float*)(p.ws + WS_FSQP) + ((size_t)((j * 2 + lsel) * 16 + tchunk)) * 2048;
+  float* fsq = (float*)(p->ws + WS_FSQP) + ((size_t)((j * 2 + lsel) * 16 + tchunk)) * 2048;
   const int nb = nchunk * 256 + wid * 32;
   float acc[32];
 #pragma unroll
@@ -219,7 +220,7 @@
     const float delta = fabsf(MIN_DECAY + (MAX_DECAY - MIN_DECAY) * ((float)c / 1023.f));
     float val = acc[q] * __expf(-tn * delta);
     if (isb && tpos == 0) val = 0.f;
-    bf16_t* rec = (bf16_t*)(p.ws + WS_FRG) + (size_t)j * FRG_J + (lsel ? FRG_L1 : 0) + (size_t)c * (4 * L + 40);
+    bf16_t* rec = (bf16_t*)(p->ws + WS_FRG) + (size_t)j * FRG_J + (lsel ? FRG_L1 : 0) + (size_t)c * (4 * L + 40);
     if (isb && tpos == 0) rec[0] = 0;
     else { const int i = isb ? (L + tpos) : (L - tpos); const bf16_t bv = f2bf(val); rec[i] = bv; rec[2 * L + 40 + i - 1] = bv; }
     acc[q] = val * val;
@@ -231,41 +232,41 @@
   if (tid < 256) { float s = 0.f; for (int k = 0; k < 64; ++k) s += h1[tid * 65 + ((k + tid) & 63)]; fsq[nchunk * 256 + tid] = s; }
 }
 
-__device__ void phase_p0(const Params& p, unsigned char* lds) {
+__device__ void phase_p0(KP p, unsigned char* lds) {
   float* fl = (float*)lds;
   const int G = gridDim.x, b = blockIdx.x, tid = tidx();
   for (int t = b; t < NT_FILT + NT_MOD / 2; t += G) {
     __syncthreads();
     if (t < NT_FILT) task_filt(p, t, fl);
-    else task_mod(p, t - NT_FILT, fl);
+    else task_mod(p, t - NT_FILT, fl, (float*)(p->ws + WS_ZT));
   }
   cvt_all(p, fl, 0, b, (NT_CVT_HALF - b + G - 1) / G, G);
   {
-    bf16_t* KS = (bf16_t*)(p.ws + WS_KS); bf16_t* VS = (bf16_t*)(p.ws + WS_VS);
+    bf16_t* KS = (bf16_t*)(p->ws + WS_KS); bf16_t* VS = (bf16_t*)(p->ws + WS_VS);
     const int n = 4 * 2 * 512 * 256;
     for (int i = b * 512 + tid; i < n; i += G * 512) {
       const int e = i & 255, pos = (i >> 8) & 511, j = (i >> 17) & 1, bb = i >> 18;
       const size_t o = ((size_t)(j * 4 + bb) * 1536 + 1024 + pos) * 256 + e;
-      KS[o] = f2bf(p.in[I_CK][i]); VS[o] = f2bf(p.in[I_CV][i]);
-    }
-  }
-}
-
-__device__ void mod_finalize(const Params& p, int late) {
+      KS[o] = f2bf(p->in[I_CK][i]); VS[o] = f2bf(p->in[I_CV][i]);
+    }
+  }
+}
+
+__device__ void mod_finalize(KP p, int late, const float* MP) {
   const int G = gridDim.x, b = blockIdx.x, tid = tidx();
-  float* MOD = (float*)(p.ws + WS_MOD); const float* MP = (const float*)(p.ws + WS_ZT);
+  float* MOD = (float*)(p->ws + WS_MOD);
   for (int i = late * (2 * 5 * 6144) + b * 512 + tid; i < (late + 1) * (2 * 5 * 6144); i += G * 512) {
     const int n = i % 6144, l = i / (5 * 6144);
-    float s = p.in[I_MODB][l * 6144 + n];
+    float s = p->in[I_MODB][l * 6144 + n];
 #pragma unroll
     for (int kc = 0; kc < 16; ++kc) s += MP[(size_t)kc * (4 * 5 * 6144) + i];
     MOD[i] = s;
   }
 }
-__device__ void phase_p0b(const Params& p) {
+__device__ void phase_p0b(KP p) {
   const int G = gridDim.x, b = blockIdx.x, tid = tidx();
-  mod_finalize(p, 0);
-  float* RN = (float*)(p.ws + WS_RNORM); const float* FS = (const float*)(p.ws + WS_FSQP);
+  mod_finalize(p, 0, (const float*)(p->ws + WS_ZT));
+  float* RN = (float*)(p->ws + WS_RNORM); const float* FS = (const float*)(p->ws + WS_FSQP);
   for (int i = b * 512 + tid; i < 4096; i += G * 512) {
     const int c = i & 1023, jl = i >> 10, nch = (jl & 1) ? 16 : 4;
     float s = 0.f;
@@ -274,10 +275,10 @@
   }
 }
 
-__device__ void phase_nm(const Params& p, int layer, int which, bool addp) {
+__device__ void phase_nm(KP p, int layer, int which, bool addp) {
   const int lane = tidx() & 63, wid = tidx() >> 6;
-  float* Y = (float*)(p.ws + WS_Y); const bf16_t* P1 = (const bf16_t*)(p.ws + WS_P1); bf16_t* XN = (bf16_t*)(p.ws + WS_XN);
-  const float* g = p.in[which ? I_NFFN : I_NMIX] + layer * D;
+  float* Y = (float*)(p->ws + WS_Y); const bf16_t* P1 = (const bf16_t*)(p->ws + WS_P1); bf16_t* XN = (bf16_t*)(p->ws + WS_XN);
+  const float* g = p->in[which ? I_NFFN : I_NMIX] + layer * D;
   const int stride = gridDim.x * 8;
   for (int ma = blockIdx.x * 8 + wid; ma < MTOK; ma += 2 * stride) {
     const int mb = ma + stride; const bool hb = mb < MTOK;
@@ -285,7 +286,7 @@
 #pragma unroll
     for (int r = 0; r < 2; ++r) {
       const int m = r == 0 ? ma : (hb ? mb : ma);
-      const float* src = layer == 0 ? (m < NPR ? p.in[I_XP] + (size_t)m * D : p.in[I_XS] + (size_t)(m - NPR) * D) : Y + (size_t)m * D;
+      const float* src = layer == 0 ? (m < NPR ? p->in[I_XP] + (size_t)m * D : p->in[I_XS] + (size_t)(m - NPR) * D) : Y + (size_t)m * D;
 #pragma unroll
       for (int i = 0; i < 4; ++i) { v[r][i] = *(const f32x4*)(src + i * 256 + lane * 4);
         if (addp) { pa[r][i] = *(const uint2*)(P1 + (size_t)m * D + i * 256 + lane * 4); pb[r][i] = *(const uint2*)(P1 + P1_HALF + (size_t)m * D + i * 256 + lane * 4); } }
@@ -303,7 +304,7 @@
         ss += v[r][i][0] * v[r][i][0] + v[r][i][1] * v[r][i][1] + v[r][i][2] * v[r][i][2] + v[r][i][3] * v[r][i][3]; }
       ss = wave_sum(ss);
       const float rs = rsqrtf(ss * (1.f / D) + EPS);
-      const float* mod = (const float*)(p.ws + WS_MOD) + (size_t)(layer * 5 + cond_of(m)) * 6144 + which * 3072;
+      const float* mod = (const float*)(p->ws + WS_MOD) + (size_t)(layer * 5 + cond_of(m)) * 6144 + which * 3072;
 #pragma unroll
       for (int i = 0; i < 4; ++i) {
         const int k = i * 256 + lane * 4;
@@ -318,16 +319,16 @@
   }
 }
 
-__device__ void phase_final(const Params& p) {
+__device__ void phase_final(KP p) {
   const int lane = tidx() & 63, wid = tidx() >> 6;
-  const float* Y = (const float*)(p.ws + WS_Y);
-  const float* g = p.in[I_FN];
+  const float* Y = (const float*)(p->ws + WS_Y);
+  const float* g = p->in[I_FN];
   for (int m = blockIdx.x * 8 + wid; m < MTOK; m += gridDim.x * 8) {
     const float* y = Y + (size_t)m * D;
     f32x4 v[4]; float ss = 0.f;
 #pragma unroll
     for (int i = 0; i < 4; ++i) { v[i] = *(const f32x4*)(y + i * 256 + lane * 4);
-      { const bf16_t* P1 = (const bf16_t*)(p.ws + WS_P1); const uint2 pa = *(const uint2*)(P1 + (size_t)m * D + i * 256 + lane * 4), pb = *(const uint2*)(P1 + P1_HALF + (size_t)m * D + i * 256 + lane * 4);
+      { const bf16_t* P1 = (const bf16_t*)(p->ws + WS_P1); const uint2 pa = *(const uint2*)(P1 + (size_t)m * D + i * 256 + lane * 4), pb = *(const uint2*)(P1 + P1_HALF + (size_t)m * D + i * 256 + lane * 4);
         v[i][0] += __uint_as_float(pa.x << 16) + __uint_as_float(pb.x << 16); v[i][1] += __uint_as_float(pa.x & 0xFFFF0000u) + __uint_as_float(pb.x & 0xFFFF0000u);
         v[i][2] += __uint_as_float(pa.y << 16) + __uint_as_float(pb.y << 16); v[i][3] += __uint_as_float(pa.y & 0xFFFF0000u) + __uint_as_float(pb.y & 0xFFFF0000u); }
       ss += v[i][0] * v[i][0] + v[i][1] * v[i][1] + v[i][2] * v[i][2] + v[i][3] * v[i][3]; }
@@ -338,7 +339,7 @@
       const int k = i * 256 + lane * 4;
       const f32x4 gg = *(const f32x4*)(g + k);
       f32x4 o; o[0] = v[i][0] * r * gg[0]; o[1] = v[i][1] * r * gg[1]; o[2] = v[i][2] * r * gg[2]; o[3] = v[i][3] * r * gg[3];
-      *(f32x4*)(p.out + (size_t)m * D + k) = o;
+      *(f32x4*)(p->out + (size_t)m * D + k) = o;
     }
   }
 }
@@ -547,47 +548,64 @@
 
 #define LDSP __attribute__((address_space(3)))
 constexpr int LC_FR = 0, LC_U = 66176, LC_X0 = LC_U + 20480, LC_S = LC_X0 + 20480, LC_Z = LC_S + 17408;
-__device__ void phase_lc(const Params& p, int j, unsigned char* lds_) {
+struct LcUnit { int lsel, L, P, REC, c0, m0; };
+__device__ __forceinline__ LcUnit lc_unit(int q) {
+  LcUnit u; u.lsel = q < 512 ? 1 : 0; const int qq = q & 511; u.c0 = (qq >> 2) * 8; u.m0 = ((u.lsel ? 4 : 0) + (qq & 3)) * 1024;
+  u.L = u.lsel ? 1024 : 256; u.P = u.L >> 5; u.REC = 4 * u.L + 40; return u;
+}
+__device__ void phase_lc(KP p, int j, unsigned char* lds_) {
   LDSP unsigned char* lds = (LDSP unsigned char*)lds_;
   const int tid = tidx(), lane = tid & 63, wid = tid >> 6, n = lane & 31, hi = lane >> 5;
-  const bf16_t* ZT = (const bf16_t*)(p.ws + WS_ZT); bf16_t* YG = (bf16_t*)(p.ws + WS_YG);
-  const float* cw = p.in[I_HCW] + (size_t)j * 3 * 3072; const float* cb = p.in[I_HCB] + (size_t)j * 3072;
-  for (int q = blockIdx.x; q < 1024; q += gridDim.x) {
-    const int lsel = q < 512 ? 1 : 0, qq = q & 511, cg = qq >> 2, tb = (lsel ? 4 : 0) + (qq & 3);
-    const int L = lsel ? 1024 : 256, P = L >> 5, REC = 4 * L + 40, c0 = cg * 8;
-    const size_t m0 = (size_t)tb * 1024;
+  const bf16_t* ZT = (const bf16_t*)(p->ws + WS_ZT); bf16_t* YG = (bf16_t*)(p->ws + WS_YG);
+  const float* cw = p->in[I_HCW] + (size_t)j * 3 * 3072; const float* cb = p->in[I_HCB] + (size_t)j * 3072;
+  u32x4 fr[9], zr[2][3]; float zh[2][3][2];
+#define LC_PREFETCH(U) do { \
+    const u32x4* src_ = (const u32x4*)((const bf16_t*)(p->ws + WS_FRG) + (size_t)j * FRG_J + ((U).lsel ? FRG_L1 : 0) + (size_t)(U).c0 * (U).REC); \
+    _Pragma("unroll") for (int i_ = 0; i_ < 9; ++i_) if (i_ * 512 + tid < (U).REC) fr[i_] = src_[i_ * 512 + tid]; \
+    _Pragma("unroll") for (int tk_ = 0; tk_ < 2; ++tk_) { const int task_ = tid + 512 * tk_, ch_ = task_ >> 7, tok0_ = (task_ & 127) * 8; \
+      const bool first_ = (tok0_ & ((U).L - 1)) == 0, last_ = ((tok0_ + 8) & ((U).L - 1)) == 0; \
+      _Pragma("unroll") for (int part_ = 0; part_ < 3; ++part_) { const bf16_t* z_ = ZT + (size_t)(part_ * 1024 + (U).c0 + ch_) * MTOK + (U).m0 + tok0_; \
+        zr[tk_][part_] = *(const u32x4*)z_; zh[tk_][part_][0] = first_ ? 0.f : bf2f(z_[-1]); zh[tk_][part_][1] = last_ ? 0.f : bf2f(z_[8]); } } } while (0)
+  int q = blockIdx.x;
+  if (q >= 1024) return;
+  LcUnit cur = lc_unit(q);
+  LC_PREFETCH(cur);
+  for (;;) {
+    const int L = cur.L, P = cur.P, REC = cur.REC, c0 = cur.c0, lsel = cur.lsel; const size_t m0 = (size_t)cur.m0;
     __syncthreads();
     {
-      const u32x4* src = (const u32x4*)((const bf16_t*)(p.ws + WS_FRG) + (size_t)j * FRG_J + (lsel ? FRG_L1 : 0) + (size_t)c0 * REC);
       LDSP u32x4* dst = (LDSP u32x4*)(lds + LC_FR);
-      for (int i = tid; i < REC; i += 512) dst[i] = src[i];
-    }
-    for (int task = tid; task < 1024; task += 512) {
-      const int ch = task >> 7, tok0 = (task & 127) * 8;
-      const bool first = (tok0 & (L - 1)) == 0, last = ((tok0 + 8) & (L - 1)) == 0;
-      float sc[3][8];
-#pragma unroll
-      for (int part = 0; part < 3; ++part) {
-        const int chn = part * 1024 + c0 + ch;
-        const bf16_t* z = ZT + (size_t)chn * MTOK + m0 + tok0;
-        const u32x4 w = *(const u32x4*)z;
-        float zv[10];
-        zv[0] = first ? 0.f : bf2f(z[-1]); zv[9] = last ? 0.f : bf2f(z[8]);
-        zv[1] = __uint_as_float(w.x << 16); zv[2] = __uint_as_float(w.x & 0xFFFF0000u); zv[3] = __uint_as_float(w.y << 16); zv[4] = __uint_as_float(w.y & 0xFFFF0000u);
-        zv[5] = __uint_as_float(w.z << 16); zv[6] = __uint_as_float(w.z & 0xFFFF0000u); zv[7] = __uint_as_float(w.w << 16); zv[8] = __uint_as_float(w.w & 0xFFFF0000u);
-        const float w0 = cw[chn], w1 = cw[3072 + chn], w2 = cw[2 * 3072 + chn], bb = cb[chn];
-#pragma unroll
-        for (int i = 0; i < 8; ++i) sc[part][i] = zv[i] * w0 + zv[i + 1] * w1 + zv[i + 2] * w2 + bb;
+#pragma unroll
+      for (int i = 0; i < 9; ++i) if (i * 512 + tid < REC) dst[i * 512 + tid] = fr[i];
+#pragma unroll
+      for (int tk = 0; tk < 2; ++tk) {
+        const int task = tid + 512 * tk, ch = task >> 7, tok0 = (task & 127) * 8;
+        float sc[3][8];
+#pragma unroll
+        for (int part = 0; part < 3; ++part) {
+          const int chn = part * 1024 + c0 + ch;
+          const u32x4 w = zr[tk][part];
+          float zv[10];
+          zv[0] = zh[tk][part][0]; zv[9] = zh[tk][part][1];
+          zv[1] = __uint_as_float(w.x << 16); zv[2] = __uint_as_float(w.x & 0xFFFF0000u); zv[3] = __uint_as_float(w.y << 16); zv[4] = __uint_as_float(w.y & 0xFFFF0000u);
+          zv[5] = __uint_as_float(w.z << 16); zv[6] = __uint_as_float(w.z & 0xFFFF0000u); zv[7] = __uint_as_float(w.w << 16); zv[8] = __uint_as_float(w.w & 0xFFFF0000u);
+          const float w0 = cw[chn], w1 = cw[3072 + chn], w2 = cw[2 * 3072 + chn], bb = cb[chn];
+#pragma unroll
+          for (int i = 0; i < 8; ++i) sc[part][i] = zv[i] * w0 + zv[i + 1] * w1 + zv[i + 2] * w2 + bb;
+        }
+        u32x4 xo, uo;
+        xo.x = pack2(sc[0][0], sc[0][1]); xo.y = pack2(sc[0][2], sc[0][3]); xo.z = pack2(sc[0][4], sc[0][5]); xo.w = pack2(sc[0][6], sc[0][7]);
+        uo.x = pack2(sc[1][0] * sc[2][0], sc[1][1] * sc[2][1]); uo.y = pack2(sc[1][2] * sc[2][2], sc[1][3] * sc[2][3]);
+        uo.z = pack2(sc[1][4] * sc[2][4], sc[1][5] * sc[2][5]); uo.w = pack2(sc[1][6] * sc[2][6], sc[1][7] * sc[2][7]);
+        const int po = (ch * 1280 + tok0 + 8 * (tok0 >> 5)) * 2;
+        *(LDSP u32x4*)(lds + LC_U + po) = uo; *(LDSP u32x4*)(lds + LC_X0 + po) = xo;
       }
-      u32x4 xo, uo;
-      xo.x = pack2(sc[0][0], sc[0][1]); xo.y = pack2(sc[0][2], sc[0][3]); xo.z = pack2(sc[0][4], sc[0][5]); xo.w = pack2(sc[0][6], sc[0][7]);
-      uo.x = pack2(sc[1][0] * sc[2][0], sc[1][1] * sc[2][1]); uo.y = pack2(sc[1][2] * sc[2][2], sc[1][3] * sc[2][3]);
-      uo.z = pack2(sc[1][4] * sc[2][4], sc[1][5] * sc[2][5]); uo.w = pack2(sc[1][6] * sc[2][6], sc[1][7] * sc[2][7]);
-      const int po = (ch * 1280 + tok0 + 8 * (tok0 >> 5)) * 2;
-      *(LDSP u32x4*)(lds + LC_U + po) = uo; *(LDSP u32x4*)(lds + LC_X0 + po) = xo;
     }
     if (tid < 4) ((LDSP unsigned*)(lds + LC_Z))[tid] = 0u;
     __syncthreads();
+    const int qn = q + gridDim.x; const bool has = qn < 1024;
+    LcUnit nxt = cur;
+    if (has) { nxt = lc_unit(qn); LC_PREFETCH(nxt); }
     f32x16 acc;
 #pragma unroll
     for (int r = 0; r < 16; ++r) acc[r] = 0.f;
@@ -613,7 +631,7 @@
 #undef LC_LOAD
     }
     {
-      const float rn = ((const float*)(p.ws + WS_RNORM))[(j * 2 + lsel) * 1024 + c0 + wid], bs = p.in[I_HBIAS][j * D + c0 + wid];
+      const float rn = ((const float*)(p->ws + WS_RNORM))[(j * 2 + lsel) * 1024 + c0 + wid], bs = p->in[I_HBIAS][j * D + c0 + wid];
       LDSP const bf16_t* uu = (LDSP const bf16_t*)(lds + LC_U) + wid * 1280 + 40 * n;
       LDSP const bf16_t* xx = (LDSP const bf16_t*)(lds + LC_X0) + wid * 1280 + 40 * n;
       LDSP bf16_t* so = (LDSP bf16_t*)(lds + LC_S) + wid * 1088 + 34 * n;
@@ -632,17 +650,20 @@
       w.z = (unsigned)so[4 * 1088] | ((unsigned)so[5 * 1088] << 16); w.w = (unsigned)so[6 * 1088] | ((unsigned)so[7 * 1088] << 16);
       *(u32x4*)(YG + (m0 + tok) * D + c0) = w;
     }
-  }
-  __syncthreads();
-}
-
-__device__ void phase_qkvpost(const Params& p, int j) {
+    if (!has) break;
+    cur = nxt; q = qn;
+  }
+#undef LC_PREFETCH
+  __syncthreads();
+}
+
+__device__ void phase_qkvpost(KP p, int j) {
   const int lane = tidx() & 63, wid = tidx() >> 6;
-  const unsigned* QKV = (const unsigned*)(p.ws + WS_QKV);
-  unsigned* Q = (unsigned*)(p.ws + WS_Q); unsigned* KP = (unsigned*)(p.ws + WS_KP); unsigned* VP = (unsigned*)(p.ws + WS_VP);
-  unsigned* KS = (unsigned*)(p.ws + WS_KS) + (size_t)j * 4 * 1536 * 128; unsigned* VS = (unsigned*)(p.ws + WS_VS) + (size_t)j * 4 * 1536 * 128;
-  const float* qn = p.in[I_QN] + j * 128; const float* kn = p.in[I_KN] + j * 128;
-  float* newk = p.out + (size_t)2 * NPR * D; float* newv = newk + (size_t)16 * 2 * 256 * 256;
+  const unsigned* QKV = (const unsigned*)(p->ws + WS_QKV);
+  unsigned* Q = (unsigned*)(p->ws + WS_Q); unsigned* KP = (unsigned*)(p->ws + WS_KP); unsigned* VP = (unsigned*)(p->ws + WS_VP);
+  unsigned* KS = (unsigned*)(p->ws + WS_KS) + (size_t)j * 4 * 1536 * 128; unsigned* VS = (unsigned*)(p->ws + WS_VS) + (size_t)j * 4 * 1536 * 128;
+  const float* qn = p->in[I_QN] + j * 128; const float* kn = p->in[I_KN] + j * 128;
+  float* newk = p->out + (size_t)2 * NPR * D; float* newv = newk + (size_t)16 * 2 * 256 * 256;
   const float qg0 = qn[2 * lane], qg1 = qn[2 * lane + 1], kg0 = kn[2 * lane], kg1 = kn[2 * lane + 1];
   const float freq = exp2f(-(float)(lane & 31) * 0.41524101186092029f);
   for (int m = blockIdx.x * 8 + wid; m < MTOK; m += gridDim.x * 8) {
@@ -823,10 +844,10 @@
 }
 }
 
-__device__ void phase_att(const Params& p, int j, unsigned char* lds) {
-  const bf16_t* Q = (const bf16_t*)(p.ws + WS_Q); bf16_t* O = (bf16_t*)(p.ws + WS_O);
-  const bf16_t* KP = (const bf16_t*)(p.ws + WS_KP); const bf16_t* VP = (const bf16_t*)(p.ws + WS_VP);
-  const bf16_t* KS = (const bf16_t*)(p.ws + WS_KS) + (size_t)j * 4 * 1536 * 256; const bf16_t* VS = (const bf16_t*)(p.ws + WS_VS) + (size_t)j * 4 * 1536 * 256;
+__device__ void phase_att(KP p, int j, unsigned char* lds) {
+  const bf16_t* Q = (const bf16_t*)(p->ws + WS_Q); bf16_t* O = (bf16_t*)(p->ws + WS_O);
+  const bf16_t* KP = (const bf16_t*)(p->ws + WS_KP); const bf16_t* VP = (const bf16_t*)(p->ws + WS_VP);
+  const bf16_t* KS = (const bf16_t*)(p->ws + WS_KS) + (size_t)j * 4 * 1536 * 256; const bf16_t* VS = (const bf16_t*)(p->ws + WS_VS) + (size_t)j * 4 * 1536 * 256;
   for (int u = blockIdx.x; u < 256; u += gridDim.x) {
     __syncthreads();
     if (u < 128) {
@@ -841,12 +862,16 @@
   }
   __syncthreads();
   if (j == 0) {
-    for (int w = (int)((blockIdx.x + gridDim.x - (128 % gridDim.x)) % gridDim.x); w < 128; w += gridDim.x) {
-      if (w < 96) { task_mod(p, 96 + w, (float*)lds); __syncthreads(); cvt_all(p, (float*)lds, 1, w * 20, 20, 1); }
-      else cvt_all(p, (float*)lds, 1, 1920 + (w - 96) * 32, 32, 1);
-    }
-    __syncthreads();
-  }
+    for (int w = (int)((blockIdx.x + gridDim.x - (128 % gridDim.x)) % gridDim.x); w < 128; w += gridDim.x)
+      cvt_all(p, (float*)lds, 1, w * 23, 23, 1);
+    __syncthreads();
+  }
+}
+
+__device__ void qkv_idle_work(KP p, unsigned char* lds) {
+  const int G = (int)gridDim.x, b = (int)blockIdx.x, first = G > 192 ? 192 : 0, nw = G - first;
+  if (b >= first) for (int t = b - first; t < 96; t += nw) task_mod(p, 96 + t, (float*)lds, (float*)(p->ws + WS_FILT));
+  __syncthreads();
 }
 
 #define XB_TMO      128
@@ -918,39 +943,42 @@
     __syncthreads();
 }
 
-__global__ void __launch_bounds__(512, 2) mega(Params p) {
+__global__ void __launch_bounds__(512, 2) mega(Params pv) {
   extern __shared__ __attribute__((aligned(16))) unsigned char lds[];
   cg::grid_group grid = cg::this_grid();
   volatile LAS unsigned* xst = (volatile LAS unsigned*)((LAS unsigned char*)lds + (LDS_BYTES - 16));
   if (threadIdx.x < 4) xst[threadIdx.x] = 0u;
   __syncthreads();
-  const XcdBarrier xbar = xcd_barrier_post((unsigned*)p.ws, xst);
-#define XN ((bf16_t*)(p.ws + WS_XN))
-#define MOD ((const float*)(p.ws + WS_MOD))
-#define RUN(stmt) do { int lv = l; asm volatile("" : "+s"(lv)); const int jv = lv >> 1; (void)jv; stmt; xcd_barrier(xbar); } while (0)
-  phase_p0(p, lds);
-  grid.sync();
-  phase_p0b(p);
-  xcd_barrier(xbar);
+  (void)xcd_barrier_post((unsigned*)((KP)__builtin_amdgcn_kernarg_segment_ptr())->ws, xst);
+#define XN ((bf16_t*)(p->ws + WS_XN))
+#define MOD ((const float*)(p->ws + WS_MOD))
+#define XBAR() do { XcdBarrier b_; b_.bar = (unsigned*)KPARAMS()->ws; b_.x = xb_xcc_id(); b_.st = xst; xcd_barrier(b_); } while (0)
+#define KPARAMS() ({ unsigned long long a_ = (unsigned long long)__builtin_amdgcn_kernarg_segment_ptr(); asm volatile("" : "+s"(a_)); (KP)a_; })
+#define RUN(stmt) do { int lv = l; asm volatile("" : "+s"(lv)); const int jv = lv >> 1; (void)jv; const KP p = KPARAMS(); stmt; XBAR(); } while (0)
+  { const KP p = KPARAMS(); phase_p0(p, lds); if (p->ph_lo != 0) grid.sync(); }
+  XBAR();
+  { const KP p = KPARAMS(); phase_p0b(p); }
+  XBAR();
 #pragma unroll 1
   for (int l = 0; l < 4; ++l) {
     RUN(phase_nm(p, lv, 0, lv > 0));
     if ((l & 1) == 0) {
-      RUN(gemm_run(lds, (const bf16_t*)(p.ws + WS_WIN) + (size_t)jv * 3072 * D, XN, 3072, MTOK, D, 1, pg8::EpiBf16{(bf16_t*)(p.ws + WS_ZT), MTOK}));
+      RUN(gemm_run(lds, (const bf16_t*)(p->ws + WS_WIN) + (size_t)jv * 3072 * D, XN, 3072, MTOK, D, 1, pg8::EpiBf16{(bf16_t*)(p->ws + WS_ZT), MTOK}));
       RUN(phase_lc(p, jv, lds));
-      RUN(gemm_run(lds, (const bf16_t*)(p.ws + WS_YG), (const bf16_t*)(p.ws + WS_WHO) + (size_t)jv * D * D, MTOK, D, D, 2, pg8::EpiGate{(bf16_t*)(p.ws + WS_P1), MOD + (size_t)lv * 5 * 6144 + 2048}));
+      RUN(gemm_run(lds, (const bf16_t*)(p->ws + WS_YG), (const bf16_t*)(p->ws + WS_WHO) + (size_t)jv * D * D, MTOK, D, D, 2, pg8::EpiGate{(bf16_t*)(p->ws + WS_P1), MOD + (size_t)lv * 5 * 6144 + 2048}));
     } else {
-      RUN(gemm_run(lds, XN, (const bf16_t*)(p.ws + WS_WQKV) + (size_t)jv * QKVD * D, MTOK, QKVD, D, 1, pg8::EpiBf16{(bf16_t*)(p.ws + WS_QKV), QKVD}));
+      RUN({ gemm_run(lds, XN, (const bf16_t*)(p->ws + WS_WQKV) + (size_t)jv * QKVD * D, MTOK, QKVD, D, 1, pg8::EpiBf16{(bf16_t*)(p->ws + WS_QKV), QKVD}); if (lv == 1) qkv_idle_work(p, lds); });
       RUN(phase_qkvpost(p, jv));
       RUN(phase_att(p, jv, lds));
-      RUN(gemm_run(lds, (const bf16_t*)(p.ws + WS_O), (const bf16_t*)(p.ws + WS_WAO) + (size_t)jv * D * D, MTOK, D, D, 2, pg8::EpiGate{(bf16_t*)(p.ws + WS_P1), MOD + (size_t)lv * 5 * 6144 + 2048}));
-    }
-    RUN({ phase_nm(p, lv, 1, true); if (lv == 1) mod_finalize(p, 1); });
-    RUN(gemm_run(lds, XN, (const bf16_t*)(p.ws + WS_WGU) + (size_t)lv * 2 * DFF * D, MTOK, 2 * DFF, D, 1, pg8::EpiSwiglu{(bf16_t*)(p.ws + WS_H)}));
-    RUN(gemm_run(lds, (const bf16_t*)(p.ws + WS_H), (const bf16_t*)(p.ws + WS_WDN) + (size_t)lv * D * DFF, MTOK, D, DFF, 2, pg8::EpiGate{(bf16_t*)(p.ws + WS_P1), MOD + (size_t)lv * 5 * 6144 + 5 * 1024}));
-  }
-  phase_final(p);
+      RUN(gemm_run(lds, (const bf16_t*)(p->ws + WS_O), (const bf16_t*)(p->ws + WS_WAO) + (size_t)jv * D * D, MTOK, D, D, 2, pg8::EpiGate{(bf16_t*)(p->ws + WS_P1), MOD + (size_t)lv * 5 * 6144 + 2048}));
+    }
+    RUN({ phase_nm(p, lv, 1, true); if (lv == 1) mod_finalize(p, 1, (const float*)(p->ws + WS_FILT)); });
+    RUN(gemm_run(lds, XN, (const bf16_t*)(p->ws + WS_WGU) + (size_t)lv * 2 * DFF * D, MTOK, 2 * DFF, D, 1, pg8::EpiSwiglu{(bf16_t*)(p->ws + WS_H)}));
+    RUN(gemm_run(lds, (const bf16_t*)(p->ws + WS_H), (const bf16_t*)(p->ws + WS_WDN) + (size_t)lv * D * DFF, MTOK, D, DFF, 2, pg8::EpiGate{(bf16_t*)(p->ws + WS_P1), MOD + (size_t)lv * 5 * 6144 + 5 * 1024}));
+  }
+  { const KP p = KPARAMS(); phase_final(p); }
 #undef RUN
+#undef KPARAMS
 #undef XN
 #undef MOD
 }
```

After: 1.499 ms. No clear change (-1.1%).
